# Kernel tuning notes

Hardware: AMD Instinct MI355X
Metric: run time of the kernel (lower is better)

Reference implementation:

```python
"""Two-layer interleaved hybrid trunk for a chunk-causal streaming encoder.

Layer 0: RMSNorm -> differential attention (rotary, block-causal chunk mask) -> residual,
         RMSNorm -> squared-ReLU MLP -> residual.
Layer 1: RMSNorm -> Griffin recurrent block (causal depthwise conv width 4 + RG-LRU) -> residual,
         RMSNorm -> squared-ReLU MLP -> residual.
Final RMSNorm.

Input  x: (BATCH, SEQ, D_MODEL) float32
Output  : (BATCH, SEQ, D_MODEL)
"""
import math
import jax, jax.numpy as jnp
from jax import lax

D_MODEL = 1024
BATCH = 8
SEQ = 4096
DEPTH = 2

CHUNK = 64
Q_BLOCK = 128
N_MIXERS = 2
ATTN_HEADS = 8
ATTN_HEAD_DIM = D_MODEL // (2 * ATTN_HEADS)
ATTN_V_DIM = 2 * ATTN_HEAD_DIM
ROPE_THETA = 10000.0
LAMBDA_STD = 0.1
D_RNN = D_MODEL
RG_BLOCK = 256
RG_HEADS = D_RNN // RG_BLOCK
CONV_WIDTH = 4
RG_C = 8.0
D_FF = 4 * D_MODEL
NORM_EPS = 1e-6
SUBLN_EPS = 1e-5


def rmsnorm(x, g, eps=NORM_EPS):
    xf = x.astype(jnp.float32)
    y = xf * lax.rsqrt(jnp.mean(xf * xf, axis=-1, keepdims=True) + eps)
    return (y * g.astype(jnp.float32)).astype(x.dtype)


def rope(t, positions):
    d = t.shape[-1]
    inv_freq = 1.0 / (ROPE_THETA ** (jnp.arange(0, d, 2, dtype=jnp.float32) / d))
    ang = positions.astype(jnp.float32)[:, None] * inv_freq[None, :]
    cos = jnp.cos(ang)[:, None, None, :]
    sin = jnp.sin(ang)[:, None, None, :]
    tf = t.astype(jnp.float32)
    t1, t2 = tf[..., : d // 2], tf[..., d // 2:]
    out = jnp.concatenate([t1 * cos - t2 * sin, t2 * cos + t1 * sin], axis=-1)
    return out.astype(t.dtype)


def diff_attention(h, w_qkv, w_o, lq1, lk1, lq2, lk2, subln_g, lambda_init):
    B, S, _ = h.shape
    H, d = ATTN_HEADS, ATTN_HEAD_DIM
    qkv = h @ w_qkv
    q, k, v = jnp.split(qkv, 3, axis=-1)
    positions = jnp.arange(S, dtype=jnp.int32)
    q = rope(q.reshape(B, S, H, 2, d), positions) * (d ** -0.5)
    k = rope(k.reshape(B, S, H, 2, d), positions)
    v = v.reshape(B, S, H, ATTN_V_DIM)
    lam = (jnp.exp(jnp.sum(lq1.astype(jnp.float32) * lk1.astype(jnp.float32)))
           - jnp.exp(jnp.sum(lq2.astype(jnp.float32) * lk2.astype(jnp.float32)))
           + lambda_init)
    n_blk = S // Q_BLOCK
    q_blocks = q.reshape(B, n_blk, Q_BLOCK, H, 2, d).transpose(1, 0, 2, 3, 4, 5)
    k_chunk = jnp.arange(S) // CHUNK

    def one_block(args):
        qb, bi = args
        q_chunk = (bi * Q_BLOCK + jnp.arange(Q_BLOCK)) // CHUNK
        allowed = k_chunk[None, :] <= q_chunk[:, None]
        s = jnp.einsum('bqhcd,bkhcd->bhcqk', qb, k).astype(jnp.float32)
        s = jnp.where(allowed[None, None, None], s, -jnp.inf)
        p = jax.nn.softmax(s, axis=-1)
        a = p[:, :, 0] - lam * p[:, :, 1]
        return jnp.einsum('bhqk,bkhe->bqhe', a.astype(v.dtype), v)

    o = lax.map(one_block, (q_blocks, jnp.arange(n_blk)))
    o = o.transpose(1, 0, 2, 3, 4).reshape(B, S, H, ATTN_V_DIM)
    o = rmsnorm(o, subln_g, SUBLN_EPS) * (1.0 - lambda_init)
    return o.reshape(B, S, H * ATTN_V_DIM) @ w_o


def causal_depthwise_conv(x, w, b):
    S = x.shape[1]
    xp = jnp.pad(x, ((0, 0), (CONV_WIDTH - 1, 0), (0, 0)))
    y = sum(xp[:, j:j + S] * w[j] for j in range(CONV_WIDTH))
    return y + b


def _lru_combine(left, right):
    a1, b1 = left
    a2, b2 = right
    return a1 * a2, a2 * b1 + b2


def recurrent_block(h, w_x, w_y, conv_w, conv_b, w_a, b_a, w_i, b_i, lam_param, w_o):
    B, S, _ = h.shape
    gate_branch = jax.nn.gelu(h @ w_y)
    xb = causal_depthwise_conv(h @ w_x, conv_w, conv_b)
    xg = xb.reshape(B, S, RG_HEADS, RG_BLOCK)
    r = jax.nn.sigmoid((jnp.einsum('bsnc,ncd->bsnd', xg, w_a).reshape(B, S, D_RNN) + b_a).astype(jnp.float32))
    i = jax.nn.sigmoid((jnp.einsum('bsnc,ncd->bsnd', xg, w_i).reshape(B, S, D_RNN) + b_i).astype(jnp.float32))
    log_a = -RG_C * r * jax.nn.softplus(-lam_param.astype(jnp.float32))
    a = jnp.exp(log_a)
    mult = jnp.sqrt(-jnp.expm1(2.0 * log_a))
    u = mult * (i * xb.astype(jnp.float32))
    _, hs = lax.associative_scan(_lru_combine, (a, u), axis=1)
    return (hs.astype(h.dtype) * gate_branch) @ w_o


def sqrelu_mlp(h, w1, w2):
    return jnp.square(jax.nn.relu(h @ w1)) @ w2


def setup_inputs(seed: int = 0) -> dict:
    key = jax.random.key(seed)
    ks = iter(jax.random.split(key, 32))
    n_attn = (DEPTH + 1) // 2
    n_rec = DEPTH // 2
    f32 = jnp.float32

    def nrm(shape, fan_in):
        return jax.random.normal(next(ks), shape, f32) * (fan_in ** -0.5)

    def gain(shape):
        return 1.0 + 0.02 * jax.random.normal(next(ks), shape, f32)

    x = jax.random.normal(next(ks), (BATCH, SEQ, D_MODEL), f32)
    mix_norm_g = gain((DEPTH, D_MODEL))
    mlp_norm_g = gain((DEPTH, D_MODEL))
    attn_w_qkv = nrm((n_attn, D_MODEL, 3 * D_MODEL), D_MODEL)
    attn_w_o = nrm((n_attn, ATTN_HEADS * ATTN_V_DIM, D_MODEL), ATTN_HEADS * ATTN_V_DIM)
    attn_lq1 = LAMBDA_STD * jax.random.normal(next(ks), (n_attn, ATTN_HEAD_DIM), f32)
    attn_lk1 = LAMBDA_STD * jax.random.normal(next(ks), (n_attn, ATTN_HEAD_DIM), f32)
    attn_lq2 = LAMBDA_STD * jax.random.normal(next(ks), (n_attn, ATTN_HEAD_DIM), f32)
    attn_lk2 = LAMBDA_STD * jax.random.normal(next(ks), (n_attn, ATTN_HEAD_DIM), f32)
    attn_subln_g = gain((n_attn, ATTN_V_DIM))
    rec_w_x = nrm((n_rec, D_MODEL, D_RNN), D_MODEL)
    rec_w_y = nrm((n_rec, D_MODEL, D_RNN), D_MODEL)
    rec_conv_w = nrm((n_rec, CONV_WIDTH, D_RNN), CONV_WIDTH)
    rec_conv_b = 0.01 * jax.random.normal(next(ks), (n_rec, D_RNN), f32)
    rec_w_a = nrm((n_rec, RG_HEADS, RG_BLOCK, RG_BLOCK), RG_BLOCK)
    rec_b_a = 0.01 * jax.random.normal(next(ks), (n_rec, D_RNN), f32)
    rec_w_i = nrm((n_rec, RG_HEADS, RG_BLOCK, RG_BLOCK), RG_BLOCK)
    rec_b_i = 0.01 * jax.random.normal(next(ks), (n_rec, D_RNN), f32)
    u = jax.random.uniform(next(ks), (n_rec, D_RNN), f32, 0.9, 0.999)
    a_base = u ** (1.0 / RG_C)
    rec_lambda = jnp.log(a_base) - jnp.log1p(-a_base)
    rec_w_o = nrm((n_rec, D_RNN, D_MODEL), D_RNN)
    mlp_w1 = nrm((DEPTH, D_MODEL, D_FF), D_MODEL)
    mlp_w2 = nrm((DEPTH, D_FF, D_MODEL), D_FF)
    final_norm_g = gain((D_MODEL,))
    return {"x": x, "mix_norm_g": mix_norm_g, "mlp_norm_g": mlp_norm_g,
            "attn_w_qkv": attn_w_qkv, "attn_w_o": attn_w_o,
            "attn_lq1": attn_lq1, "attn_lk1": attn_lk1, "attn_lq2": attn_lq2, "attn_lk2": attn_lk2,
            "attn_subln_g": attn_subln_g,
            "rec_w_x": rec_w_x, "rec_w_y": rec_w_y, "rec_conv_w": rec_conv_w, "rec_conv_b": rec_conv_b,
            "rec_w_a": rec_w_a, "rec_b_a": rec_b_a, "rec_w_i": rec_w_i, "rec_b_i": rec_b_i,
            "rec_lambda": rec_lambda, "rec_w_o": rec_w_o,
            "mlp_w1": mlp_w1, "mlp_w2": mlp_w2, "final_norm_g": final_norm_g}


def reference(x, mix_norm_g, mlp_norm_g, attn_w_qkv, attn_w_o, attn_lq1, attn_lk1, attn_lq2, attn_lk2,
              attn_subln_g, rec_w_x, rec_w_y, rec_conv_w, rec_conv_b, rec_w_a, rec_b_a, rec_w_i, rec_b_i,
              rec_lambda, rec_w_o, mlp_w1, mlp_w2, final_norm_g):
    for layer in range(DEPTH):
        h = rmsnorm(x, mix_norm_g[layer])
        j = layer // N_MIXERS
        if layer % N_MIXERS == 0:
            lambda_init = 0.8 - 0.6 * math.exp(-0.3 * layer)
            x = x + diff_attention(h, attn_w_qkv[j], attn_w_o[j], attn_lq1[j], attn_lk1[j],
                                   attn_lq2[j], attn_lk2[j], attn_subln_g[j], lambda_init)
        else:
            x = x + recurrent_block(h, rec_w_x[j], rec_w_y[j], rec_conv_w[j], rec_conv_b[j],
                                    rec_w_a[j], rec_b_a[j], rec_w_i[j], rec_b_i[j],
                                    rec_lambda[j], rec_w_o[j])
        x = x + sqrelu_mlp(rmsnorm(x, mlp_norm_g[layer]), mlp_w1[layer], mlp_w2[layer])
    return rmsnorm(x, final_norm_g)
```

## Files before the change

kernel.hip:

```cpp
#include <hip/hip_runtime.h>
#include <stdint.h>
#include <cstdio>

#define LAS __attribute__((address_space(3)))
typedef unsigned short bf16_t;
typedef float f32x4 __attribute__((ext_vector_type(4)));
typedef unsigned u32x4 __attribute__((ext_vector_type(4)));
typedef unsigned u32x2 __attribute__((ext_vector_type(2)));

constexpr int BATCH = 8, SEQ = 4096, DM = 1024, FF = 4096, M = BATCH * SEQ;
constexpr int NH = 8;
constexpr float NORM_EPS = 1e-6f, SUBLN_EPS = 1e-5f;
constexpr float LAMBDA_INIT = 0.2f;
constexpr float C2 = 0.18033688011112042f;

constexpr size_t MiB = 1u << 20;
constexpr size_t WS_CTL = 0, CTL_ZERO_BYTES = 2 * MiB;
constexpr size_t WS_SSQ = 1 * MiB;
constexpr size_t WS_PAR = 2 * MiB;
constexpr size_t WS_ROPE = 3 * MiB;
constexpr size_t WS_WQKV = 4 * MiB, WS_WO = 10 * MiB, WS_W1 = 12 * MiB  , WS_W2 = 28 * MiB  , WS_WYX = 44 * MiB, WS_WG = 48 * MiB, WS_WRO = 49 * MiB;
constexpr size_t WS_XB = 52 * MiB;
constexpr size_t WS_R = 116 * MiB;
constexpr size_t WS_Q = WS_R, WS_K = WS_R + 64 * MiB, WS_V = WS_R + 128 * MiB, WS_H = WS_R;
constexpr size_t WS_Y = WS_R, WS_XC = WS_R + 64 * MiB, WS_XP = WS_R + 128 * MiB, WS_LAU = WS_R + 128 * MiB;
constexpr size_t WS_END = WS_R + 256 * MiB;

struct Params { const float* in[23]; float* out; unsigned char* ws; };

enum { I_X = 0, I_MIXG, I_MLPG, I_WQKV, I_WO, I_LQ1, I_LK1, I_LQ2, I_LK2, I_SUBG, I_RWX, I_RWY, I_CONVW, I_CONVB, I_RWA, I_RBA, I_RWI, I_RBI, I_RLAM, I_RWO, I_W1, I_W2, I_FING };

__device__ __forceinline__ float bf2f(unsigned b) { return __uint_as_float(b << 16); }
__device__ __forceinline__ unsigned f2bf(float f) { unsigned u = __float_as_uint(f); return (u + 0x7fffu + ((u >> 16) & 1u)) >> 16; }
__device__ __forceinline__ unsigned pk2(float lo, float hi) { return f2bf(lo) | (f2bf(hi) << 16); }
__device__ __forceinline__ u32x4 pk8(f32x4 a, f32x4 b) { u32x4 w; w.x = pk2(a[0], a[1]); w.y = pk2(a[2], a[3]); w.z = pk2(b[0], b[1]); w.w = pk2(b[2], b[3]); return w; }
__device__ __forceinline__ void unpk8(u32x4 w, float* f) { f[0] = bf2f(w.x & 0xffffu); f[1] = bf2f(w.x >> 16); f[2] = bf2f(w.y & 0xffffu); f[3] = bf2f(w.y >> 16);
    f[4] = bf2f(w.z & 0xffffu); f[5] = bf2f(w.z >> 16); f[6] = bf2f(w.w & 0xffffu); f[7] = bf2f(w.w >> 16); }
__device__ __forceinline__ float wave_sum(float v) {
#pragma unroll
    for (int o = 1; o < 64; o <<= 1) v += __shfl_xor(v, o);
    return v;
}
__device__ __forceinline__ float sigmoidf_(float x) { return 1.0f / (1.0f + __expf(-x)); }
__device__ __forceinline__ float gelu_tanh(float x) { const float z = 0.7978845608028654f * (x + 0.044715f * x * x * x); return x / (1.0f + __expf(-2.0f * z)); }

__device__ __forceinline__ int rope_phys(int d) { return d < 32 ? 8 * (d >> 2) + (d & 3) : 8 * ((d - 32) >> 2) + 4 + (d & 3); }

__device__ const double INV_FREQ[32] = {1.0, 0.7498942093324559, 0.5623413251903491, 0.4216965034285822, 0.31622776601683794, 0.23713737056616552, 0.1778279410038923, 0.1333521432163324, 0.1,
    0.07498942093324558, 0.05623413251903491, 0.042169650342858224, 0.03162277660168379, 0.023713737056616554, 0.01778279410038923, 0.01333521432163324, 0.01, 0.007498942093324558,
    0.005623413251903491, 0.004216965034285823, 0.0031622776601683794, 0.0023713737056616554, 0.0017782794100389228, 0.001333521432163324, 0.001, 0.0007498942093324559,
    0.0005623413251903491, 0.00042169650342858224, 0.00031622776601683794, 0.00023713737056616554, 0.00017782794100389227, 0.0001333521432163324};

__device__ __forceinline__ void sincos_d(double ang, float& s, float& c) {
    const double k = __builtin_rint(ang * 0.6366197723675814);
    const double r = ang - k * 1.5707963267948966;
    const double r2 = r * r;
    double sp = -1.0 / 1307674368000.0; sp = sp * r2 + 1.0 / 6227020800.0; sp = sp * r2 - 1.0 / 39916800.0; sp = sp * r2 + 1.0 / 362880.0; sp = sp * r2 - 1.0 / 5040.0; sp = sp * r2 + 1.0 / 120.0; sp = sp * r2 - 1.0 / 6.0; sp = sp * r2 + 1.0;
    const double sn = sp * r;
    double cp = 1.0 / 87178291200.0; cp = cp * r2 - 1.0 / 479001600.0; cp = cp * r2 + 1.0 / 3628800.0; cp = cp * r2 - 1.0 / 40320.0; cp = cp * r2 + 1.0 / 720.0; cp = cp * r2 - 1.0 / 24.0; cp = cp * r2 + 0.5; const double cs = 1.0 - cp * r2;
    const int q = ((int)k) & 3;
    const double ss = (q == 0) ? sn : (q == 1) ? cs : (q == 2) ? -sn : -cs;
    const double cc = (q == 0) ? cs : (q == 1) ? -sn : (q == 2) ? -cs : sn;
    s = (float)ss; c = (float)cc;
}

template <class RowMap>
__device__ __forceinline__ void tr_item(const float* W, int N, int K, bf16_t* WT, const float* g, LAS float* scr, int item, int lane, RowMap rm) {
    const int nblk = N / 32, kb = item / nblk, nb = item % nblk, k0 = 64 * kb, n0 = 32 * nb;
#pragma unroll 8
    for (int i = 0; i < 32; ++i) { const int kk = 2 * i + (lane >> 5); float v = W[(size_t)(k0 + kk) * N + n0 + (lane & 31)]; if (g) v *= g[k0 + kk]; scr[kk * 33 + (lane & 31)] = v; }
    asm volatile("s_waitcnt lgkmcnt(0)" ::: "memory");
    const int c = lane & 7;
#pragma unroll
    for (int j = 0; j < 4; ++j) { const int n = (lane >> 3) + 8 * j; const LAS float* s = scr + (8 * c) * 33 + n;
        u32x4 o; o.x = pk2(s[0 * 33], s[1 * 33]); o.y = pk2(s[2 * 33], s[3 * 33]); o.z = pk2(s[4 * 33], s[5 * 33]); o.w = pk2(s[6 * 33], s[7 * 33]);
        *(u32x4*)(WT + (size_t)rm(n0 + n) * K + k0 + 8 * c) = o; }
    asm volatile("s_waitcnt lgkmcnt(0)" ::: "memory");
}
struct MapId { int base; __device__ __forceinline__ int operator()(int n) const { return base + n; } };
struct MapQKV { __device__ __forceinline__ int operator()(int n) const { return n < 2048 ? (n & ~63) + rope_phys(n & 63) : n; } };
struct MapGate { int base; __device__ __forceinline__ int operator()(int d) const { return base + 8 * (d >> 2) + (d & 3); } };

__device__ __forceinline__ void prologue_work(const Params& p, int gw, int nw, int lane, LAS float* scr) {
    unsigned char* ws = p.ws;
    constexpr int IT_QKV = 16 * 96, IT_SQ = 16 * 32, IT_W1 = 16 * 128, IT_W2 = 64 * 32, IT_G = 4 * 8;
    constexpr int NIT = IT_QKV + IT_SQ + 2 * IT_W1 + 2 * IT_W2 + 2 * IT_SQ + 8 * IT_G + IT_SQ;
    for (int it = gw; it < NIT; it += nw) {
        int r = it;
        if (r < IT_QKV) { tr_item(p.in[I_WQKV], 3072, 1024, (bf16_t*)(ws + WS_WQKV), p.in[I_MIXG], scr, r, lane, MapQKV{}); continue; } r -= IT_QKV;
        if (r < IT_SQ) { tr_item(p.in[I_WO], 1024, 1024, (bf16_t*)(ws + WS_WO), nullptr, scr, r, lane, MapId{0}); continue; } r -= IT_SQ;
        if (r < 2 * IT_W1) { const int l = r / IT_W1; tr_item(p.in[I_W1] + (size_t)l * 1024 * 4096, 4096, 1024, (bf16_t*)(ws + WS_W1 + l * 8 * MiB), p.in[I_MLPG] + l * 1024, scr, r % IT_W1, lane, MapId{0}); continue; } r -= 2 * IT_W1;
        if (r < 2 * IT_W2) { const int l = r / IT_W2; tr_item(p.in[I_W2] + (size_t)l * 1024 * 4096, 1024, 4096, (bf16_t*)(ws + WS_W2 + l * 8 * MiB), nullptr, scr, r % IT_W2, lane, MapId{0}); continue; } r -= 2 * IT_W2;
        if (r < IT_SQ) { tr_item(p.in[I_RWY], 1024, 1024, (bf16_t*)(ws + WS_WYX), p.in[I_MIXG] + 1024, scr, r, lane, MapId{0}); continue; } r -= IT_SQ;
        if (r < IT_SQ) { tr_item(p.in[I_RWX], 1024, 1024, (bf16_t*)(ws + WS_WYX), p.in[I_MIXG] + 1024, scr, r, lane, MapId{1024}); continue; } r -= IT_SQ;
        if (r < 8 * IT_G) { const int w = r / IT_G, grp = w & 3, isi = w >> 2;
            tr_item(p.in[isi ? I_RWI : I_RWA] + (size_t)grp * 65536, 256, 256, (bf16_t*)(ws + WS_WG), nullptr, scr, r % IT_G, lane, MapGate{grp * 512 + isi * 4}); continue; } r -= 8 * IT_G;
        tr_item(p.in[I_RWO], 1024, 1024, (bf16_t*)(ws + WS_WRO), nullptr, scr, r, lane, MapId{0});
    }
    float* par = (float*)(ws + WS_PAR);
    float* cosT = (float*)(ws + WS_ROPE); float* sinT = cosT + 4096 * 32;
    for (int e = gw * 64 + lane; e < 4096 * 32; e += nw * 64) { const int pos = e >> 5, i = e & 31; float s, c; sincos_d((double)pos * INV_FREQ[i], s, c); cosT[e] = c; sinT[e] = s; }
    for (int c = gw * 64 + lane; c < 1024; c += nw * 64) {
        const float x = -p.in[I_RLAM][c]; const float z = __expf(-fabsf(x));
        const float l1p = (z < 0.02f) ? z * (1.0f + z * (-0.5f + z * (0.33333333f + z * (-0.25f + z * 0.2f)))) : __logf(1.0f + z);
        par[256 + c] = 8.0f * (fmaxf(x, 0.f) + l1p);
    }
    if (gw == 0) { float a = p.in[I_LQ1][lane] * p.in[I_LK1][lane], b = p.in[I_LQ2][lane] * p.in[I_LK2][lane]; a = wave_sum(a); b = wave_sum(b);
        if (lane == 0) par[0] = expf(a) - expf(b) + LAMBDA_INIT; }
    bf16_t* XB = (bf16_t*)(ws + WS_XB); float* ssq0 = (float*)(ws + WS_SSQ);
    for (int m = gw; m < M; m += nw) {
        const f32x4* xr = (const f32x4*)(p.in[I_X] + (size_t)m * DM) + lane; float s = 0.f;
        u32x2* o8 = (u32x2*)(XB + (size_t)m * DM) + lane;
#pragma unroll
        for (int j = 0; j < 4; ++j) { const f32x4 v = xr[64 * j]; s += (v.x * v.x + v.y * v.y) + (v.z * v.z + v.w * v.w); u32x2 w; w.x = pk2(v.x, v.y); w.y = pk2(v.z, v.w); o8[64 * j] = w; }
        s = wave_sum(s); if (lane == 0) ssq0[m] = s;
    }
}

struct EpiQKV {
    const float* ssq; const float* cosT; const float* sinT; bf16_t* Q;
    struct Ctx { float rs; int pos; };
    __device__ __forceinline__ Ctx row(int r) const { Ctx c; c.rs = rsqrtf(ssq[r] * (1.0f / DM) + NORM_EPS); c.pos = r & (SEQ - 1); return c; }
    __device__ __forceinline__ float apply(const Ctx& c, int r, int c0, f32x4 lo, f32x4 hi) const {
        lo = lo * c.rs; hi = hi * c.rs;
        const int sec = c0 >> 10, cc = c0 & 1023;
        if (sec < 2) { const int g = (c0 & 63) >> 3; const f32x4 cs = *(const f32x4*)(cosT + c.pos * 32 + 4 * g), sn = *(const f32x4*)(sinT + c.pos * 32 + 4 * g);
            f32x4 nlo = lo * cs - hi * sn, nhi = hi * cs + lo * sn; if (sec == 0) { nlo = nlo * C2; nhi = nhi * C2; } lo = nlo; hi = nhi; }
        *(u32x4*)(Q + (size_t)sec * ((size_t)M * DM) + (size_t)r * DM + cc) = pk8(lo, hi);
        return 0.f;
    }
    __device__ __forceinline__ void row_end(int, float) const {}
    static constexpr bool HAS_ROW_END = false;
};
struct EpiRes {
    const float* xin; float* xout; bf16_t* XB; float* ssq;
    struct Ctx { int dummy; };
    __device__ __forceinline__ Ctx row(int) const { return Ctx{0}; }
    __device__ __forceinline__ float apply(const Ctx&, int r, int c0, f32x4 lo, f32x4 hi) const {
        const size_t off = (size_t)r * DM + c0;
        const f32x4 a = *(const f32x4*)(xin + off) + lo, b = *(const f32x4*)(xin + off + 4) + hi;
        *(f32x4*)(xout + off) = a; *(f32x4*)(xout + off + 4) = b;
        if (XB) *(u32x4*)(XB + off) = pk8(a, b);
        return (a[0] * a[0] + a[1] * a[1]) + (a[2] * a[2] + a[3] * a[3]) + (b[0] * b[0] + b[1] * b[1]) + (b[2] * b[2] + b[3] * b[3]);
    }
    __device__ __forceinline__ void row_end(int r, float s) const { if (ssq) atomicAdd(ssq + r, s); }
    static constexpr bool HAS_ROW_END = true;
};
struct EpiUp {
    const float* ssq; bf16_t* H;
    struct Ctx { float rs; };
    __device__ __forceinline__ Ctx row(int r) const { return Ctx{rsqrtf(ssq[r] * (1.0f / DM) + NORM_EPS)}; }
    __device__ __forceinline__ float apply(const Ctx& c, int r, int c0, f32x4 lo, f32x4 hi) const {
        lo = lo * c.rs; hi = hi * c.rs;
#pragma unroll
        for (int j = 0; j < 4; ++j) { const float a = fmaxf(lo[j], 0.f), b = fmaxf(hi[j], 0.f); lo[j] = a * a; hi[j] = b * b; }
        *(u32x4*)(H + (size_t)r * FF + c0) = pk8(lo, hi); return 0.f;
    }
    __device__ __forceinline__ void row_end(int, float) const {}
    static constexpr bool HAS_ROW_END = false;
};
struct EpiRecIn {
    const float* ssq; bf16_t* Y; bf16_t* XP;
    struct Ctx { float rs; };
    __device__ __forceinline__ Ctx row(int r) const { return Ctx{rsqrtf(ssq[r] * (1.0f / DM) + NORM_EPS)}; }
    __device__ __forceinline__ float apply(const Ctx& c, int r, int c0, f32x4 lo, f32x4 hi) const {
        lo = lo * c.rs; hi = hi * c.rs;
        if (c0 < 1024) {
#pragma unroll
            for (int j = 0; j < 4; ++j) { lo[j] = gelu_tanh(lo[j]); hi[j] = gelu_tanh(hi[j]); }
            *(u32x4*)(Y + (size_t)r * DM + c0) = pk8(lo, hi);
        } else *(u32x4*)(XP + (size_t)r * DM + (c0 - 1024)) = pk8(lo, hi);
        return 0.f;
    }
    __device__ __forceinline__ void row_end(int, float) const {}
    static constexpr bool HAS_ROW_END = false;
};
struct EpiGates {
    const float* ba; const float* bi; const float* sp8; const bf16_t* XC; bf16_t* LAU;
    struct Ctx { int dummy; };
    __device__ __forceinline__ Ctx row(int) const { return Ctx{0}; }
    __device__ __forceinline__ float apply(const Ctx&, int r, int c0, f32x4 lo, f32x4 hi) const {
        const int grp = c0 >> 9, q = (c0 & 511) >> 3, ch = grp * 256 + 4 * q;
        const f32x4 b_a = *(const f32x4*)(ba + ch), b_i = *(const f32x4*)(bi + ch), sp = *(const f32x4*)(sp8 + ch);
        const u32x2 xw = *(const u32x2*)(XC + (size_t)r * DM + ch);
        const float xc[4] = {bf2f(xw.x & 0xffffu), bf2f(xw.x >> 16), bf2f(xw.y & 0xffffu), bf2f(xw.y >> 16)};
        unsigned w[4];
#pragma unroll
        for (int j = 0; j < 4; ++j) {
            const float rg = sigmoidf_(lo[j] + b_a[j]), ig = sigmoidf_(hi[j] + b_i[j]);
            const float la = -rg * sp[j];
            const float t = 2.0f * la;
            const float om = (t > -0.05f) ? -t * (1.0f + t * (0.5f + t * (0.16666667f + t * 0.041666668f))) : 1.0f - __expf(t);
            const float u = sqrtf(fmaxf(om, 0.f)) * ig * xc[j];
            w[j] = pk2(la, u);
        }
        u32x4 o; o.x = w[0]; o.y = w[1]; o.z = w[2]; o.w = w[3];
        *(u32x4*)(LAU + ((size_t)r * DM + ch) * 2) = o; return 0.f;
    }
    __device__ __forceinline__ void row_end(int, float) const {}
    static constexpr bool HAS_ROW_END = false;
};

__global__ void __launch_bounds__(256) k_prologue(Params p) {
    __shared__ float scr[4][64 * 33];
    const int lane = threadIdx.x & 63, wave = threadIdx.x >> 6;
    prologue_work(p, blockIdx.x * 4 + wave, gridDim.x * 4, lane, (LAS float*)&scr[wave][0]);
}

template <class Epi>
__global__ void __launch_bounds__(256) k_gemm_naive(const bf16_t* A, int lda, const bf16_t* Bt, int ldb, int K, int agrp, Epi epi) {
    __shared__ float As[32][68]; __shared__ float Bs[32][132];
    const int tid = threadIdx.x, tx = tid & 15, ty = tid >> 4;
    const int n0 = blockIdx.x * 128, m0 = blockIdx.y * 64;
    const int acol = agrp ? (n0 >> 9) * 256 : 0;
    float acc[4][8];
#pragma unroll
    for (int i = 0; i < 4; ++i)
#pragma unroll
        for (int j = 0; j < 8; ++j) acc[i][j] = 0.f;
    for (int k0 = 0; k0 < K; k0 += 32) {
        { const int row = tid >> 2, kc = (tid & 3) * 8; float f[8]; unpk8(*(const u32x4*)(A + (size_t)(m0 + row) * lda + acol + k0 + kc), f);
#pragma unroll
          for (int e = 0; e < 8; ++e) As[kc + e][row] = f[e]; }
#pragma unroll
        for (int j = 0; j < 2; ++j) { const int idx = tid + 256 * j, row = idx >> 2, kc = (idx & 3) * 8; float f[8]; unpk8(*(const u32x4*)(Bt + (size_t)(n0 + row) * ldb + k0 + kc), f);
#pragma unroll
          for (int e = 0; e < 8; ++e) Bs[kc + e][row] = f[e]; }
        __syncthreads();
#pragma unroll 4
        for (int k = 0; k < 32; ++k) {
            const f32x4 a = *(const f32x4*)&As[k][ty * 4]; const f32x4 b0 = *(const f32x4*)&Bs[k][tx * 8], b1 = *(const f32x4*)&Bs[k][tx * 8 + 4];
#pragma unroll
            for (int i = 0; i < 4; ++i) {
#pragma unroll
                for (int j = 0; j < 4; ++j) { acc[i][j] += a[i] * b0[j]; acc[i][4 + j] += a[i] * b1[j]; } }
        }
        __syncthreads();
    }
#pragma unroll
    for (int i = 0; i < 4; ++i) { const int r = m0 + ty * 4 + i; const typename Epi::Ctx c = epi.row(r);
        const float s = epi.apply(c, r, n0 + tx * 8, (f32x4){acc[i][0], acc[i][1], acc[i][2], acc[i][3]}, (f32x4){acc[i][4], acc[i][5], acc[i][6], acc[i][7]});
        if (Epi::HAS_ROW_END) epi.row_end(r, s); }
}

constexpr int ATN_LDS = (64 * 129 * 2 + 64 * 128 + 2 * 64 * 65 + 256) * 4;
static_assert(ATN_LDS <= 135168, "simple attention scratch must stay below the LDS control words");
__global__ void __launch_bounds__(256) k_attn_naive(Params p) {
    extern __shared__ __attribute__((aligned(16))) float sm[];
    float* Qs = sm; float* Ks = Qs + 64 * 129; float* Vs = Ks + 64 * 129; float* Ss = Vs + 64 * 128; float* scl = Ss + 2 * 64 * 65; float* linv = scl + 128;
    const int tid = threadIdx.x;
    const int wg = blockIdx.x; const int qc = 63 - (wg >> 6), bh = wg & 63, b = bh >> 3, h = bh & 7;
    const bf16_t* Qg = (const bf16_t*)(p.ws + WS_Q); const bf16_t* Kg = (const bf16_t*)(p.ws + WS_K); const bf16_t* Vg = (const bf16_t*)(p.ws + WS_V);
    bf16_t* Og = (bf16_t*)(p.ws + WS_Q);
    const float lam = ((const float*)(p.ws + WS_PAR))[0];
    const size_t rowq = (size_t)b * SEQ + qc * 64;
#pragma unroll
    for (int i = 0; i < 4; ++i) { const int idx = tid + 256 * i, row = idx >> 4, pc = idx & 15; float f[8]; unpk8(*(const u32x4*)(Qg + (rowq + row) * DM + h * 128 + pc * 8), f);
#pragma unroll
        for (int e = 0; e < 8; ++e) Qs[row * 129 + pc * 8 + e] = f[e]; }
    const int r = tid >> 2, part = tid & 3;
    float o1[32], o2[32];
#pragma unroll
    for (int j = 0; j < 32; ++j) { o1[j] = 0.f; o2[j] = 0.f; }
    float mrun = -INFINITY, lrun = 0.f;
    for (int jt = 0; jt <= qc; ++jt) {
        const size_t rowk = (size_t)b * SEQ + jt * 64;
        __syncthreads();
#pragma unroll
        for (int i = 0; i < 4; ++i) { const int idx = tid + 256 * i, row = idx >> 4, pc = idx & 15; float f[8];
            unpk8(*(const u32x4*)(Kg + (rowk + row) * DM + h * 128 + pc * 8), f);
#pragma unroll
            for (int e = 0; e < 8; ++e) Ks[row * 129 + pc * 8 + e] = f[e];
            unpk8(*(const u32x4*)(Vg + (rowk + row) * DM + h * 128 + pc * 8), f);
#pragma unroll
            for (int e = 0; e < 8; ++e) Vs[row * 128 + pc * 8 + e] = f[e]; }
        __syncthreads();
#pragma unroll
        for (int c = 0; c < 2; ++c) {
            float acc[16];
#pragma unroll
            for (int kk = 0; kk < 16; ++kk) acc[kk] = 0.f;
            for (int d = 0; d < 64; ++d) { const float qv = Qs[r * 129 + c * 64 + d];
#pragma unroll
                for (int kk = 0; kk < 16; ++kk) acc[kk] += qv * Ks[(part * 16 + kk) * 129 + c * 64 + d]; }
#pragma unroll
            for (int kk = 0; kk < 16; ++kk) Ss[(c * 64 + r) * 65 + part * 16 + kk] = acc[kk];
        }
        __syncthreads();
        if (tid < 128) { float* s = Ss + tid * 65; float mx = -INFINITY;
            for (int k = 0; k < 64; ++k) mx = fmaxf(mx, s[k]);
            const float mn = fmaxf(mrun, mx), sc = exp2f(mrun - mn); float sum = 0.f;
            for (int k = 0; k < 64; ++k) { const float e = exp2f(s[k] - mn); s[k] = e; sum += e; }
            lrun = lrun * sc + sum; mrun = mn; scl[tid] = sc; }
        __syncthreads();
        { const float s1 = scl[r], s2 = scl[64 + r];
#pragma unroll
          for (int j = 0; j < 32; ++j) { o1[j] *= s1; o2[j] *= s2; }
          for (int k = 0; k < 64; ++k) { const float p1 = Ss[r * 65 + k], p2 = Ss[(64 + r) * 65 + k];
#pragma unroll
              for (int j4 = 0; j4 < 8; ++j4) { const f32x4 v = *(const f32x4*)&Vs[k * 128 + part * 32 + 4 * j4];
#pragma unroll
                  for (int e = 0; e < 4; ++e) { o1[4 * j4 + e] += p1 * v[e]; o2[4 * j4 + e] += p2 * v[e]; } } } }
    }
    __syncthreads();
    if (tid < 128) linv[tid] = 1.0f / lrun;
    __syncthreads();
    { const float i1 = linv[r], i2 = linv[64 + r] * lam; float ss = 0.f;
#pragma unroll
      for (int j = 0; j < 32; ++j) { o1[j] = o1[j] * i1 - o2[j] * i2; ss += o1[j] * o1[j]; }
      ss += __shfl_xor(ss, 1); ss += __shfl_xor(ss, 2);
      const float rn = rsqrtf(ss * (1.0f / 128.0f) + SUBLN_EPS) * (1.0f - LAMBDA_INIT);
      const float* g = p.in[I_SUBG] + part * 32;
      bf16_t* orow = Og + (rowq + r) * DM + h * 128 + part * 32;
#pragma unroll
      for (int j8 = 0; j8 < 4; ++j8) { f32x4 a, bq;
#pragma unroll
          for (int e = 0; e < 4; ++e) { a[e] = o1[8 * j8 + e] * rn * g[8 * j8 + e]; bq[e] = o1[8 * j8 + 4 + e] * rn * g[8 * j8 + 4 + e]; }
          *(u32x4*)(orow + 8 * j8) = pk8(a, bq); } }
}

__global__ void __launch_bounds__(256) k_conv(Params p) {
    const bf16_t* XP = (const bf16_t*)(p.ws + WS_XP); bf16_t* XC = (bf16_t*)(p.ws + WS_XC);
    const float* cw = p.in[I_CONVW]; const float* cb = p.in[I_CONVB];
    for (size_t i = (size_t)blockIdx.x * 256 + threadIdx.x; i < (size_t)M * 128; i += (size_t)gridDim.x * 256) {
        const int row = (int)(i >> 7), c = (int)(i & 127) * 8, t = row & (SEQ - 1);
        float acc[8];
#pragma unroll
        for (int e = 0; e < 8; ++e) acc[e] = cb[c + e];
#pragma unroll
        for (int j = 0; j < 4; ++j) { const int tt = t - 3 + j; if (tt >= 0) { float f[8]; unpk8(*(const u32x4*)(XP + (size_t)(row - 3 + j) * DM + c), f);
#pragma unroll
            for (int e = 0; e < 8; ++e) acc[e] += cw[j * DM + c + e] * f[e]; } }
        *(u32x4*)(XC + (size_t)row * DM + c) = pk8((f32x4){acc[0], acc[1], acc[2], acc[3]}, (f32x4){acc[4], acc[5], acc[6], acc[7]});
    }
}

__global__ void __launch_bounds__(256) k_scan_naive(Params p) {
    const unsigned* LAU = (const unsigned*)(p.ws + WS_LAU); bf16_t* Y = (bf16_t*)(p.ws + WS_Y);
    const int id = blockIdx.x * 256 + threadIdx.x; const int b = id >> 10, c = id & 1023;
    float h = 0.f;
    const size_t base = (size_t)b * SEQ * DM + c;
#pragma unroll 8
    for (int t = 0; t < SEQ; ++t) { const unsigned w = LAU[base + (size_t)t * DM]; const float la = bf2f(w & 0xffffu), u = bf2f(w >> 16);
        h = __expf(la) * h + u; const float y = bf2f(Y[base + (size_t)t * DM]); Y[base + (size_t)t * DM] = (bf16_t)f2bf(h * y); }
}

__global__ void __launch_bounds__(256) k_final_norm(Params p) {
    const int lane = threadIdx.x & 63; const int gw = blockIdx.x * 4 + (threadIdx.x >> 6), nw = gridDim.x * 4;
    const f32x4* g4 = (const f32x4*)p.in[I_FING] + lane;
    for (int m = gw; m < M; m += nw) { f32x4* xr = (f32x4*)(p.out + (size_t)m * DM) + lane; f32x4 v[4]; float s = 0.f;
#pragma unroll
        for (int j = 0; j < 4; ++j) { v[j] = xr[64 * j]; s += (v[j].x * v[j].x + v[j].y * v[j].y) + (v[j].z * v[j].z + v[j].w * v[j].w); }
        const float rs = rsqrtf(wave_sum(s) * (1.0f / DM) + NORM_EPS);
#pragma unroll
        for (int j = 0; j < 4; ++j) xr[64 * j] = v[j] * rs * g4[64 * j]; }
}


namespace pg8 {
#define PG8_LAS __attribute__((address_space(3)))
typedef short bf16x8 __attribute__((ext_vector_type(8)));
constexpr int BM = 256, BK = 64, HALF = 128, HTB = HALF * BK * 2  , STAGE_BYTES = 8 * HTB, NXCD = 8, WGM = 8;
__host__ __device__ __forceinline__ int lds_byte(int r, int c) { const int st = (r >> 4) * 2 + (c >> 5), rr = r & 15, cc = c & 31, ob = rr * 64 + cc * 2; return st * 1024 + (ob ^ (((ob >> 9) & 1) << 5)); }
__host__ __device__ __forceinline__ void stage_rc(int b, int& R, int& C) { const int st = b / 1024, sb = b % 1024, swz = sb ^ (((sb >> 9) & 1) << 5); R = (st >> 1) * 16 + swz / 64; C = (st & 1) * 32 + (swz % 64) / 2; }
__host__ __device__ __forceinline__ int perm32(int rho) { const int n = rho >> 4, i = rho & 15; return 8 * (i >> 2) + 4 * n + (i & 3); }
struct Unit { int pm, pn; };
struct Gemm { const bf16_t* A; const bf16_t* Bt; int M, N, K, lda, ldb, agrp; };
struct StaticOrder {
    int nM, nN, nwg, G, c;
    __host__ __device__ void init(int M, int N, int G_, int c_) { nM = M / BM; nN = N / BM; nwg = nM * nN; G = G_; c = c_; }
    __host__ __device__ bool next(int i, Unit& u) const {
        const long L = (long)i * G + c; if (L >= nwg) return false;
        int wgid = (int)L; { const int q = nwg / NXCD, r = nwg % NXCD, xcd = wgid % NXCD, off = wgid / NXCD; wgid = (xcd < r ? xcd * (q + 1) : r * (q + 1) + (xcd - r) * q) + off; }
        const int nig = WGM * nN, gid = wgid / nig, fm = gid * WGM, gsz = (nM - fm) < WGM ? (nM - fm) : WGM;
        u.pm = fm + ((wgid % nig) % gsz); u.pn = (wgid % nig) / gsz; return true;
    }
    __device__ __forceinline__ void a_ready(const Unit&) const {}
    __device__ __forceinline__ void done(const Unit&) const {}
};
template <class E8> struct EpiAdapt {
    static constexpr bool PERM = true, AFTER_DRAIN = false; E8 e;
    __device__ __forceinline__ void operator()(const f32x4 (&acc)[2][2][4][2], const Unit& u, int wr, int wc, int fr, int fq) const {
#pragma unroll
        for (int ai = 0; ai < 2; ++ai)
#pragma unroll
            for (int m = 0; m < 4; ++m) { const int row = u.pm * BM + ai * HALF + wr * 64 + m * 16 + fr; const typename E8::Ctx cx = e.row(row); float s = 0.f;
#pragma unroll
                for (int bj = 0; bj < 2; ++bj) s += e.apply(cx, row, u.pn * BM + bj * HALF + wc * 32 + 8 * fq, acc[ai][bj][m][0], acc[ai][bj][m][1]);
                if (E8::HAS_ROW_END) { s += __shfl_xor(s, 16); s += __shfl_xor(s, 32); if (fq == 0) e.row_end(row, s); } }
    }
};
template <class Epi, class Sched, bool ALIGN_EPI = false, bool SP2 = false>
__device__ __forceinline__ void gemm_phase(PG8_LAS unsigned char* lds, const Gemm g, const Sched& S, const Epi& E) {
    const int tid = threadIdx.x, wid = __builtin_amdgcn_readfirstlane(tid >> 6), lane = tid & 63, wr = wid >> 2, wc = wid & 3, fr = lane & 15, fq = lane >> 4;
    const int K = g.K, nt = K / BK;
    unsigned voffA[2], voffB[2];
#pragma unroll
    for (int i = 0; i < 2; ++i) { int R, C; stage_rc(tid * 16 + i * 8192, R, C); const int Rb = Epi::PERM ? ((R & ~31) + perm32(R & 31)) : R;
        voffA[i] = (unsigned)(R * g.lda + C) * 2u; voffB[i] = (unsigned)(Rb * g.ldb + C) * 2u; }
    const size_t kstep = (size_t)(BK * 2);
    const size_t hstepA = (size_t)HALF * g.lda * 2, hstepB = (size_t)HALF * g.ldb * 2;
    const size_t tstepA = 2 * hstepA, tstepB = 2 * hstepB;
#define PG8_ABASE(un) ((const char*)g.A + (size_t)(un).pm * tstepA + (g.agrp ? (size_t)((un).pn >> 1) * 512 : (size_t)0))
    const unsigned ldsw = (unsigned)wid * 1024u;
    const int aoff = lds_byte(wr * 64 + fr, fq * 8), boff = lds_byte(wc * 32 + fr, fq * 8);
#define PG8_SA(b, h) (((b) * 2 + (h)) * HTB)
#define PG8_SB(b, h) ((4 + (b) * 2 + (h)) * HTB)
#define PG8_STAGE(bufoff, gbase, voff) do { _Pragma("unroll") for (int _i = 0; _i < 2; ++_i) \
        __builtin_amdgcn_global_load_lds((const unsigned*)((const char*)(gbase) + (voff)[_i]), (PG8_LAS unsigned*)(lds + (bufoff) + ldsw + _i * 8192), 16, 0, 0); } while (0)
#define PG8_LDA(dst, b, h) do { _Pragma("unroll") for (int m = 0; m < 4; ++m) _Pragma("unroll") for (int k = 0; k < 2; ++k) dst[m][k] = *(const PG8_LAS bf16x8*)(lds + PG8_SA(b, h) + aoff + m * 2048 + k * 1024); } while (0)
#define PG8_LDB(dst, b, h) do { _Pragma("unroll") for (int n = 0; n < 2; ++n) _Pragma("unroll") for (int k = 0; k < 2; ++k) dst[n][k] = *(const PG8_LAS bf16x8*)(lds + PG8_SB(b, h) + boff + n * 2048 + k * 1024); } while (0)
#define PG8_MMA(ai, bj, At, Bt) do { __builtin_amdgcn_s_setprio(1); _Pragma("unroll") for (int m = 0; m < 4; ++m) _Pragma("unroll") for (int n = 0; n < 2; ++n) _Pragma("unroll") for (int k = 0; k < 2; ++k) \
        acc[ai][bj][m][n] = __builtin_amdgcn_mfma_f32_16x16x32_bf16(Bt[n][k], At[m][k], acc[ai][bj][m][n], 0, 0, 0); __builtin_amdgcn_s_setprio(0); } while (0)
#define PG8_WAIT_V(n) asm volatile("s_waitcnt vmcnt(" #n ")" ::: "memory")
#define PG8_WAIT_L(n) asm volatile("s_waitcnt lgkmcnt(" #n ")" ::: "memory")
#define PG8_BAR __builtin_amdgcn_s_barrier()
#define PG8_SCHED __builtin_amdgcn_sched_barrier(0)
    Unit cur, nxt; int ui = 0;
    if (!S.next(0, cur)) return;
    f32x4 acc[2][2][4][2];
#pragma unroll
    for (int a = 0; a < 2; ++a)
#pragma unroll
        for (int b = 0; b < 2; ++b)
#pragma unroll
            for (int m = 0; m < 4; ++m)
#pragma unroll
                for (int n = 0; n < 2; ++n) acc[a][b][m][n] = (f32x4){0.f, 0.f, 0.f, 0.f};
    bf16x8 At[4][2], B0[2][2], B1[2][2];
    const char* cA = PG8_ABASE(cur); const char* cB = (const char*)g.Bt + (size_t)cur.pn * tstepB;
    S.a_ready(cur);
    if constexpr (SP2) {
        PG8_STAGE(PG8_SB(0, 0), cB, voffB); PG8_STAGE(PG8_SB(0, 1), cB + hstepB, voffB); PG8_STAGE(PG8_SA(0, 0), cA, voffA); PG8_STAGE(PG8_SA(0, 1), cA + hstepA, voffA);
        if (wr == 1) PG8_BAR;
        PG8_WAIT_V(2); PG8_BAR;
        PG8_STAGE(PG8_SB(1, 0), cB + kstep, voffB); PG8_STAGE(PG8_SA(1, 0), cA + kstep, voffA); PG8_STAGE(PG8_SB(1, 1), cB + hstepB + kstep, voffB);
        PG8_WAIT_V(6); PG8_BAR;
    } else {
        PG8_STAGE(PG8_SB(0, 0), cB, voffB); PG8_STAGE(PG8_SA(0, 0), cA, voffA); PG8_STAGE(PG8_SB(0, 1), cB + hstepB, voffB); PG8_STAGE(PG8_SA(0, 1), cA + hstepA, voffA);
        if (wr == 1) PG8_BAR;
        PG8_WAIT_V(4); PG8_BAR;
        PG8_STAGE(PG8_SB(1, 0), cB + kstep, voffB); PG8_STAGE(PG8_SA(1, 0), cA + kstep, voffA); PG8_STAGE(PG8_SB(1, 1), cB + hstepB + kstep, voffB);
        PG8_WAIT_V(6); PG8_BAR;
    }
    for (;;) {
        const bool has_next = S.next(ui + 1, nxt);
        const char* nA = has_next ? PG8_ABASE(nxt) : cA; const char* nB = has_next ? (const char*)g.Bt + (size_t)nxt.pn * tstepB : cB;
        for (int t = 0; t < nt; t += 2) {
            const bool last = (t == nt - 2);
            const char* a1 = cA + (size_t)(t + 1) * kstep;
            const char* a2 = last ? nA : cA + (size_t)(t + 2) * kstep; const char* b2 = last ? nB : cB + (size_t)(t + 2) * kstep;
            const char* a3 = a2 + kstep; const char* b3 = b2 + kstep;
            if (last && has_next) S.a_ready(nxt);
            if constexpr (SP2) {
            PG8_LDB(B0, 0, 0); PG8_LDB(B1, 0, 1); PG8_SCHED; PG8_LDA(At, 0, 0); PG8_STAGE(PG8_SA(1, 1), a1 + hstepA, voffA);
            PG8_WAIT_V(8); PG8_WAIT_L(0); PG8_BAR; PG8_MMA(0, 0, At, B0); PG8_MMA(0, 1, At, B1); PG8_BAR; PG8_SCHED;
            PG8_LDA(At, 0, 1); PG8_STAGE(PG8_SB(0, 0), b2, voffB); PG8_STAGE(PG8_SB(0, 1), b2 + hstepB, voffB); PG8_STAGE(PG8_SA(0, 0), a2, voffA);
            PG8_WAIT_V(8); PG8_WAIT_L(0); PG8_BAR; PG8_MMA(1, 0, At, B0); PG8_MMA(1, 1, At, B1); PG8_BAR; PG8_SCHED;
            PG8_LDB(B0, 1, 0); PG8_LDB(B1, 1, 1); PG8_SCHED; PG8_LDA(At, 1, 0); PG8_STAGE(PG8_SA(0, 1), a2 + hstepA, voffA);
            PG8_WAIT_V(8); PG8_WAIT_L(0); PG8_BAR; PG8_MMA(0, 0, At, B0); PG8_MMA(0, 1, At, B1); PG8_BAR; PG8_SCHED;
            PG8_LDA(At, 1, 1); PG8_STAGE(PG8_SB(1, 0), b3, voffB); PG8_STAGE(PG8_SB(1, 1), b3 + hstepB, voffB); PG8_STAGE(PG8_SA(1, 0), a3, voffA);
            PG8_WAIT_V(8); PG8_WAIT_L(0); PG8_BAR; PG8_MMA(1, 0, At, B0); PG8_MMA(1, 1, At, B1); PG8_BAR; PG8_SCHED;
            } else {
            PG8_LDB(B0, 0, 0); PG8_SCHED; PG8_LDA(At, 0, 0); PG8_STAGE(PG8_SA(1, 1), a1 + hstepA, voffA);
            PG8_WAIT_L(8); PG8_BAR; PG8_WAIT_L(0); PG8_MMA(0, 0, At, B0); PG8_BAR; PG8_SCHED;
            PG8_LDB(B1, 0, 1); PG8_STAGE(PG8_SB(0, 0), b2, voffB);
            PG8_BAR; PG8_WAIT_L(0); PG8_MMA(0, 1, At, B1); PG8_BAR;
            PG8_LDA(At, 0, 1); PG8_STAGE(PG8_SA(0, 0), a2, voffA);
            PG8_BAR; PG8_WAIT_L(0); PG8_MMA(1, 0, At, B0); PG8_BAR; PG8_SCHED;
            PG8_STAGE(PG8_SB(0, 1), b2 + hstepB, voffB);
            PG8_WAIT_V(6); PG8_BAR; PG8_MMA(1, 1, At, B1); PG8_BAR;
            PG8_LDB(B0, 1, 0); PG8_SCHED; PG8_LDA(At, 1, 0); PG8_STAGE(PG8_SA(0, 1), a2 + hstepA, voffA);
            PG8_WAIT_L(8); PG8_BAR; PG8_WAIT_L(0); PG8_MMA(0, 0, At, B0); PG8_BAR; PG8_SCHED;
            PG8_LDB(B1, 1, 1); PG8_STAGE(PG8_SB(1, 0), b3, voffB);
            PG8_BAR; PG8_WAIT_L(0); PG8_MMA(0, 1, At, B1); PG8_BAR;
            PG8_LDA(At, 1, 1); PG8_STAGE(PG8_SA(1, 0), a3, voffA);
            PG8_BAR; PG8_WAIT_L(0); PG8_MMA(1, 0, At, B0); PG8_BAR; PG8_SCHED;
            PG8_STAGE(PG8_SB(1, 1), b3 + hstepB, voffB);
            PG8_WAIT_V(6); PG8_BAR; PG8_MMA(1, 1, At, B1); PG8_BAR;
            }
        }
        if constexpr (ALIGN_EPI) { if (wr == 0) PG8_BAR; }
        if constexpr (!Epi::AFTER_DRAIN) { E(acc, cur, wr, wc, fr, fq); S.done(cur); }
        if (!has_next) break;
#pragma unroll
        for (int a = 0; a < 2; ++a)
#pragma unroll
            for (int b = 0; b < 2; ++b)
#pragma unroll
                for (int m = 0; m < 4; ++m)
#pragma unroll
                    for (int n = 0; n < 2; ++n) acc[a][b][m][n] = (f32x4){0.f, 0.f, 0.f, 0.f};
        cur = nxt; cA = nA; cB = nB; ++ui;
        if constexpr (ALIGN_EPI) { if (wr == 1) PG8_BAR; }
    }
    PG8_WAIT_V(0);
    if constexpr (!ALIGN_EPI) { if (wr == 0) PG8_BAR; }
    PG8_BAR;
    if constexpr (Epi::AFTER_DRAIN) { E.fused(acc, cur, wr, wc, fr, fq, lds, wid, lane); S.done(cur); }
#undef PG8_SA
#undef PG8_SB
#undef PG8_STAGE
#undef PG8_LDA
#undef PG8_LDB
#undef PG8_MMA
#undef PG8_WAIT_V
#undef PG8_WAIT_L
#undef PG8_BAR
#undef PG8_SCHED
#undef PG8_ABASE
}
}

constexpr int NWAVES = 8;
constexpr int RING_BYTES = 131072, LDSCTL_OFF = 135168, MISC_OFF = LDSCTL_OFF + 320, LDS_BYTES = 147456;
constexpr int CW_BAR = 4096;
constexpr int NPH = 14;
#define GAS __attribute__((address_space(1)))
typedef GAS unsigned gu32;
#define RLX_AGENT __ATOMIC_RELAXED, __HIP_MEMORY_SCOPE_AGENT
#define XB_TMO      128
#define XB_XCNT(j)  (256  + 64 * (j))
#define XB_XSUB(j)  (1280 + 64 * (j))
#define XB_XGEN(j)  (2304 + 64 * (j))
#define XB_TOP      3328
#define XB_TOPGEN   3392
#define XCD_BAR_WORDS 3456
#define XB_SPIN_CAP (1u << 18)

__device__ __forceinline__ unsigned xb_ld(unsigned* p)              { return __hip_atomic_load(p, __ATOMIC_RELAXED, __HIP_MEMORY_SCOPE_AGENT); }
__device__ __forceinline__ unsigned xb_add(unsigned* p, unsigned v) { return __hip_atomic_fetch_add(p, v, __ATOMIC_RELAXED, __HIP_MEMORY_SCOPE_AGENT); }
__device__ __forceinline__ unsigned xb_xcc_id() { return (unsigned)__builtin_amdgcn_s_getreg((3 << 11) | 20) & 0xFu; }
#define XB_SPIN(cond, bar) do { unsigned _sp = 0; while (cond) { __builtin_amdgcn_s_sleep(1); \
    if ((++_sp & 255u) == 0u) { if (xb_ld(&(bar)[XB_TMO])) break; if (_sp > XB_SPIN_CAP) { atomicAdd(&(bar)[XB_TMO], 1u); break; } } } } while (0)

struct XcdBarrier {
    unsigned* bar; unsigned x;
    volatile LAS unsigned* st;
};

__device__ __forceinline__ XcdBarrier xcd_barrier_post(unsigned* bar, volatile LAS unsigned* st) {
    XcdBarrier b; b.bar = bar; b.x = xb_xcc_id(); b.st = st;
    if (threadIdx.x == 0) (void)xb_add(&bar[XB_XCNT(b.x)], 1u);
    return b;
}
__device__ __forceinline__ void xcd_barrier_complete(unsigned* bar, unsigned x, unsigned& nloc, unsigned& nx) {
    const unsigned G = gridDim.x * gridDim.y * gridDim.z;
    unsigned sum, cnt, mine, sp = 0u;
    for (;;) {
        sum = 0u; cnt = 0u; mine = 0u;
#pragma unroll
        for (unsigned j = 0; j < 16; ++j) { const unsigned c = xb_ld(&bar[XB_XCNT(j)]); sum += c; cnt += (c > 0u) ? 1u : 0u; mine = (j == x) ? c : mine; }
        if (sum == G) break;
        __builtin_amdgcn_s_sleep(1);
        if ((++sp & 255u) == 0u) { if (xb_ld(&bar[XB_TMO])) break; if (sp > XB_SPIN_CAP) { atomicAdd(&bar[XB_TMO], 1u); break; } }
    }
    nloc = mine > 0u ? mine : 1u; nx = cnt > 0u ? cnt : 1u;
}

__device__ __forceinline__ void xcd_barrier(const XcdBarrier& b) {
    asm volatile("s_waitcnt vmcnt(0)" ::: "memory");
    __syncthreads();
    if (threadIdx.x == 0) {
        unsigned* bar = b.bar;
        __builtin_amdgcn_s_waitcnt(0);
        unsigned nloc = b.st[0], nx = b.st[1];
        if (nloc == 0u) { xcd_barrier_complete(bar, b.x, nloc, nx); b.st[0] = nloc; b.st[1] = nx; }
        const unsigned old = xb_add(&bar[XB_XSUB(b.x)], 1u);
        const unsigned gen = old / nloc;
        if (old + 1u == (gen + 1u) * nloc) {
            __builtin_amdgcn_fence(__ATOMIC_RELEASE, "agent");
            asm volatile("s_waitcnt vmcnt(0)" ::: "memory");
            const unsigned og = xb_add(&bar[XB_TOP], 1u);
            const unsigned tg = og / nx;
            if (og + 1u == (tg + 1u) * nx) xb_add(&bar[XB_TOPGEN], 1u);
            else XB_SPIN(xb_ld(&bar[XB_TOPGEN]) == tg, bar);
            __builtin_amdgcn_fence(__ATOMIC_ACQUIRE, "agent");
            xb_add(&bar[XB_XGEN(b.x)], 1u);
            asm volatile("s_waitcnt vmcnt(0)" ::: "memory");
        } else {
            XB_SPIN(xb_ld(&bar[XB_XGEN(b.x)]) == gen, bar);
            __builtin_amdgcn_fence(__ATOMIC_ACQUIRE, "agent");
            asm volatile("s_waitcnt vmcnt(0)" ::: "memory");
        }
    }
    __syncthreads();
}


namespace attn {
using bf16x8 = __attribute__((ext_vector_type(8))) short;
using s16x4 = __attribute__((ext_vector_type(4))) short;
using f32x16 = __attribute__((ext_vector_type(16))) float;
typedef short v4i16_t __attribute__((ext_vector_type(4)));
typedef __attribute__((address_space(3))) const char* lds_cptr;
constexpr int SLOTB = 16384, NSLOT = 3;
constexpr int LDS_K = 0, LDS_V = NSLOT * SLOTB, LDS_WS = 2 * NSLOT * SLOTB, LDS_END = LDS_WS + 8 * 256;
constexpr int STG_ROW = 132;
#ifndef ATTN_THR
#define ATTN_THR 8
#endif
__device__ __forceinline__ int crow(int r, int hi) { return (r & 3) + 8 * (r >> 2) + 4 * hi; }
#define SBAR() __builtin_amdgcn_sched_barrier(0)
#define WAIT_BAR(N) asm volatile("s_waitcnt vmcnt(" #N ") lgkmcnt(0)\n\ts_barrier" ::: "memory")
__device__ __forceinline__ void glds16(const void* gsrc, unsigned lds_dst) { unsigned keep;
    asm volatile("s_mov_b32 %0, m0\n\ts_mov_b32 m0, %2\n\ts_nop 0\n\tglobal_load_lds_dwordx4 %1, off\n\ts_mov_b32 m0, %0" : "=&s"(keep) : "v"(gsrc), "s"(lds_dst) : "memory"); }
typedef float f32x2_t __attribute__((ext_vector_type(2))); typedef __bf16 bf16x2_t __attribute__((ext_vector_type(2)));
__device__ __forceinline__ unsigned cvtpk(float lo, float hi) { f32x2_t v = {lo, hi}; bf16x2_t b = __builtin_convertvector(v, bf16x2_t); return __builtin_bit_cast(unsigned, b); }
__device__ __forceinline__ s16x4 vtr(lds_cptr p) { return __builtin_bit_cast(s16x4, __builtin_amdgcn_ds_read_tr16_b64_v4i16((__attribute__((address_space(3))) v4i16_t*)p)); }
__device__ __forceinline__ bf16x8 ldk(lds_cptr p) { return *(const __attribute__((address_space(3))) bf16x8*)p; }
__device__ __forceinline__ float swapmax(float m) { auto rr = __builtin_amdgcn_permlane32_swap(__float_as_uint(m), __float_as_uint(m), false, false); return __builtin_fmaxf(__uint_as_float(rr[0]), __uint_as_float(rr[1])); }
__device__ __forceinline__ float swapsum(float m) { auto rr = __builtin_amdgcn_permlane32_swap(__float_as_uint(m), __float_as_uint(m), false, false); return __uint_as_float(rr[0]) + __uint_as_float(rr[1]); }

__device__ __forceinline__ void attn_unit(int b, int h, int j, const bf16_t* Q, const bf16_t* __restrict__ K, const bf16_t* __restrict__ V, bf16_t* O, const float* subg, float lam, LAS unsigned char* shm) {
    const int tid = threadIdx.x, lane = tid & 63, r32 = lane & 31, hi = lane >> 5; const int wid = __builtin_amdgcn_readfirstlane(tid >> 6);
    const int rg = wid >> 1, c = wid & 1;
    const size_t rowbase = (size_t)b * SEQ; const int q0 = j * 128;
    const int NT = 2 * j + 2;
    const int NTW = 2 * j + 1 + (rg >> 1);
    const bf16_t* Qw = Q + (rowbase + q0 + rg * 32) * DM + h * 128 + c * 64;
    const char* Kh = (const char*)(K + rowbase * DM + h * 128); const char* Vh = (const char*)(V + rowbase * DM + h * 128);
    const unsigned lds0 = (unsigned)(uintptr_t)shm;
    LAS float* wsf = (LAS float*)(shm + LDS_WS) + wid * 64;
    const char* ksrc[2]; const char* vsrc[2];
#pragma unroll
    for (int i = 0; i < 2; ++i) { const int p = 2 * wid + i, key = 4 * p + (lane >> 4), ch = (lane & 15) ^ (key & 15); ksrc[i] = Kh + (size_t)key * (DM * 2) + ch * 16;
        const int d0 = p >> 2, kg = p & 3, vkey = 16 * kg + (lane >> 2); vsrc[i] = Vh + (size_t)vkey * (DM * 2) + d0 * 64 + (lane & 3) * 16; }
    const unsigned kdst = lds0 + LDS_K + wid * 2048, vdst = lds0 + LDS_V + wid * 2048;
#define DMA_K(t, slot) do { glds16(ksrc[0] + (size_t)(t) * (64 * DM * 2), (unsigned)__builtin_amdgcn_readfirstlane(kdst + (slot))); glds16(ksrc[1] + (size_t)(t) * (64 * DM * 2), (unsigned)__builtin_amdgcn_readfirstlane(kdst + (slot) + 1024)); } while (0)
#define DMA_V(t, slot) do { glds16(vsrc[0] + (size_t)(t) * (64 * DM * 2), (unsigned)__builtin_amdgcn_readfirstlane(vdst + (slot))); glds16(vsrc[1] + (size_t)(t) * (64 * DM * 2), (unsigned)__builtin_amdgcn_readfirstlane(vdst + (slot) + 1024)); } while (0)
    const lds_cptr shm3 = (lds_cptr)shm;
    const int kch = ((8 * c + hi) ^ (r32 & 15)) * 16;
    const lds_cptr kp0 = shm3 + LDS_K + r32 * 256;
    const lds_cptr vp0 = shm3 + LDS_V + ((lane >> 4) & 1) * 32 + (lane & 3) * 8 + (4 * hi + ((lane & 15) >> 2)) * 64;
#define KFR(slot, kb, ks) ldk(kp0 + (slot) + (kb) * 8192 + (kch ^ ((ks) * 32)))
    DMA_K(0, 0); DMA_V(0, 0); DMA_K(1, SLOTB);
    bf16x8 qr[4];
#pragma unroll
    for (int ks = 0; ks < 4; ++ks) qr[ks] = *reinterpret_cast<const bf16x8*>(&Qw[(size_t)r32 * DM + ks * 16 + hi * 8]);
    if (2 < NT) DMA_K(2, 2 * SLOTB);
    float mhat = 0.f, l_reg = 0.f; f32x16 o[4];
#pragma unroll
    for (int d = 0; d < 4; ++d) o[d] = f32x16{};
    bool resc = false;
    f32x16 C0, C1;
    u32x4 pw0, pw1, pw2, pw3;
    bf16x8 kf[8];
    int sl_prev = 0, sl_cur = 0, sl_next = SLOTB;
#define ROT() do { sl_prev = sl_cur; sl_cur = sl_next; sl_next = (sl_next == (NSLOT - 1) * SLOTB) ? 0 : sl_next + SLOTB; } while (0)
#define RESC() do { if (resc) { asm volatile("s_waitcnt lgkmcnt(0)" ::: "memory"); \
        _Pragma("unroll") for (int d_ = 0; d_ < 4; ++d_) _Pragma("unroll") for (int r = 0; r < 16; ++r) o[d_][r] *= wsf[crow(r, hi)]; } } while (0)
#define PKW(P, B) cvtpk(P[B], P[B + 1])
#define PAF(k) __builtin_bit_cast(bf16x8, pw##k)
#define PIN(x) asm volatile("" : "+v"(x))
#define MX3(a, b, c) __builtin_fmaxf(__builtin_fmaxf((a), (b)), (c))
#define EX(v) __builtin_amdgcn_exp2f(v)
    WAIT_BAR(0);
    {
#pragma unroll
        for (int i = 0; i < 8; ++i) kf[i] = KFR(0, i >> 2, i & 3);
        C0 = f32x16{}; C1 = f32x16{};
#pragma unroll
        for (int ks = 0; ks < 4; ++ks) { C0 = __builtin_amdgcn_mfma_f32_32x32x16_bf16(kf[ks], qr[ks], C0, 0, 0, 0); C1 = __builtin_amdgcn_mfma_f32_32x32x16_bf16(kf[4 + ks], qr[ks], C1, 0, 0, 0); }
        float a = C0[0];
#pragma unroll
        for (int r = 1; r < 16; ++r) a = __builtin_fmaxf(a, C0[r]);
#pragma unroll
        for (int r = 0; r < 16; ++r) a = __builtin_fmaxf(a, C1[r]);
        const float rm = swapmax(a); mhat = rm; float sacc = 0.f;
#pragma unroll
        for (int r = 0; r < 16; ++r) { C0[r] = EX(C0[r] - rm); C1[r] = EX(C1[r] - rm); sacc += C0[r] + C1[r]; }
        l_reg = sacc;
        pw0 = (u32x4){PKW(C0, 0), PKW(C0, 2), PKW(C0, 4), PKW(C0, 6)}; pw1 = (u32x4){PKW(C0, 8), PKW(C0, 10), PKW(C0, 12), PKW(C0, 14)};
        pw2 = (u32x4){PKW(C1, 0), PKW(C1, 2), PKW(C1, 4), PKW(C1, 6)}; pw3 = (u32x4){PKW(C1, 8), PKW(C1, 10), PKW(C1, 12), PKW(C1, 14)};
    }
    WAIT_BAR(0);
    if (3 < NT) DMA_K(3, 0);
    DMA_V(1, SLOTB);
    ROT();
#pragma unroll
    for (int i = 0; i < 8; ++i) kf[i] = KFR(sl_cur, i >> 2, i & 3);
    WAIT_BAR(4);
    s16x4 vlo[8], vhi[8];
#define VFR(i) (bf16x8){vlo[i][0], vlo[i][1], vlo[i][2], vlo[i][3], vhi[i][0], vhi[i][1], vhi[i][2], vhi[i][3]}
#define VRD(i, d0) do { vlo[i] = vtr(vp_ + ((d0) * 4096 + ((i) & 3) * 1024)); vhi[i] = vtr(vp_ + ((d0) * 4096 + ((i) & 3) * 1024 + 512)); } while (0)
#define GAPA(MF, i, d0) do { VRD(i, d0); SBAR(); MF; SBAR(); } while (0)
#define GAPB(MF, X, B, PWN, W) do { MF; X[B] = EX(X[B]); X[B + 1] = EX(X[B + 1]); sacc += X[B]; sacc += X[B + 1]; PWN[W] = PKW(X, B); PIN(sacc); PIN(PWN); SBAR(); } while (0)
#define KRD(G, i) do { if (G) { kf[i] = KFR(sl_next, (i) >> 2, (i) & 3); SBAR(); } } while (0)
#define STEP(t, GK, GV, GL) do { SBAR(); \
    const lds_cptr vp_ = vp0 + sl_prev; u32x4 pn0, pn1, pn2, pn3; \
    { const float nm_ = -mhat; _Pragma("unroll") for (int r = 0; r < 16; ++r) { C0[r] = nm_; C1[r] = nm_; } } \
    GAPA(C0 = __builtin_amdgcn_mfma_f32_32x32x16_bf16(kf[0], qr[0], C0, 0, 0, 0), 0, 0); \
    GAPA(C1 = __builtin_amdgcn_mfma_f32_32x32x16_bf16(kf[4], qr[0], C1, 0, 0, 0), 4, 1); \
    GAPA(C0 = __builtin_amdgcn_mfma_f32_32x32x16_bf16(kf[1], qr[1], C0, 0, 0, 0), 1, 0); \
    GAPA(C1 = __builtin_amdgcn_mfma_f32_32x32x16_bf16(kf[5], qr[1], C1, 0, 0, 0), 5, 1); \
    GAPA(C0 = __builtin_amdgcn_mfma_f32_32x32x16_bf16(kf[2], qr[2], C0, 0, 0, 0), 2, 0); \
    GAPA(C1 = __builtin_amdgcn_mfma_f32_32x32x16_bf16(kf[6], qr[2], C1, 0, 0, 0), 6, 1); \
    GAPA(C0 = __builtin_amdgcn_mfma_f32_32x32x16_bf16(kf[3], qr[3], C0, 0, 0, 0), 3, 0); \
    GAPA(C1 = __builtin_amdgcn_mfma_f32_32x32x16_bf16(kf[7], qr[3], C1, 0, 0, 0), 7, 1); \
    if (GK) { DMA_K((t) + 3, sl_cur); } if (GV) { DMA_V((t) + 1, sl_next); } \
    { float a = MX3(C0[0], C0[1], C1[0]), b2 = MX3(C0[2], C0[3], C1[1]); a = MX3(a, C1[2], C1[3]); \
      _Pragma("unroll") for (int r = 4; r < 16; r += 4) { a = MX3(a, C0[r], C0[r + 1]); b2 = MX3(b2, C0[r + 2], C0[r + 3]); a = MX3(a, C1[r], C1[r + 1]); b2 = MX3(b2, C1[r + 2], C1[r + 3]); } \
      const float rm = swapmax(__builtin_fmaxf(a, b2)); \
      resc = false; \
      if (__builtin_expect(__any(rm > (float)ATTN_THR), 0)) { const float dl = __builtin_fmaxf(rm, 0.f); mhat += dl; \
        _Pragma("unroll") for (int r = 0; r < 16; ++r) { C0[r] -= dl; C1[r] -= dl; } \
        const float f = __builtin_amdgcn_exp2f(-dl); l_reg *= f; if (hi == 0) wsf[r32] = f; resc = true; } } \
    float sacc = 0.f; \
    SBAR(); \
    GAPB(o[0] = __builtin_amdgcn_mfma_f32_32x32x16_bf16(PAF(0), VFR(0), o[0], 0, 0, 0), C0, 0, pn0, 0);  VRD(0, 2); SBAR(); \
    GAPB(o[1] = __builtin_amdgcn_mfma_f32_32x32x16_bf16(PAF(0), VFR(4), o[1], 0, 0, 0), C0, 2, pn0, 1);  VRD(4, 3); SBAR(); \
    GAPB(o[0] = __builtin_amdgcn_mfma_f32_32x32x16_bf16(PAF(1), VFR(1), o[0], 0, 0, 0), C0, 4, pn0, 2);  VRD(1, 2); SBAR(); \
    GAPB(o[1] = __builtin_amdgcn_mfma_f32_32x32x16_bf16(PAF(1), VFR(5), o[1], 0, 0, 0), C0, 6, pn0, 3);  VRD(5, 3); SBAR(); \
    GAPB(o[0] = __builtin_amdgcn_mfma_f32_32x32x16_bf16(PAF(2), VFR(2), o[0], 0, 0, 0), C0, 8, pn1, 0);  VRD(2, 2); SBAR(); \
    GAPB(o[1] = __builtin_amdgcn_mfma_f32_32x32x16_bf16(PAF(2), VFR(6), o[1], 0, 0, 0), C0, 10, pn1, 1); VRD(6, 3); SBAR(); \
    GAPB(o[0] = __builtin_amdgcn_mfma_f32_32x32x16_bf16(PAF(3), VFR(3), o[0], 0, 0, 0), C0, 12, pn1, 2); VRD(3, 2); SBAR(); \
    GAPB(o[1] = __builtin_amdgcn_mfma_f32_32x32x16_bf16(PAF(3), VFR(7), o[1], 0, 0, 0), C0, 14, pn1, 3); VRD(7, 3); SBAR(); \
    KRD(GL, 0); GAPB(o[2] = __builtin_amdgcn_mfma_f32_32x32x16_bf16(PAF(0), VFR(0), o[2], 0, 0, 0), C1, 0, pn2, 0); \
    KRD(GL, 1); GAPB(o[3] = __builtin_amdgcn_mfma_f32_32x32x16_bf16(PAF(0), VFR(4), o[3], 0, 0, 0), C1, 2, pn2, 1); \
    KRD(GL, 2); GAPB(o[2] = __builtin_amdgcn_mfma_f32_32x32x16_bf16(PAF(1), VFR(1), o[2], 0, 0, 0), C1, 4, pn2, 2); \
    KRD(GL, 3); GAPB(o[3] = __builtin_amdgcn_mfma_f32_32x32x16_bf16(PAF(1), VFR(5), o[3], 0, 0, 0), C1, 6, pn2, 3); \
    KRD(GL, 4); GAPB(o[2] = __builtin_amdgcn_mfma_f32_32x32x16_bf16(PAF(2), VFR(2), o[2], 0, 0, 0), C1, 8, pn3, 0); \
    KRD(GL, 5); GAPB(o[3] = __builtin_amdgcn_mfma_f32_32x32x16_bf16(PAF(2), VFR(6), o[3], 0, 0, 0), C1, 10, pn3, 1); \
    KRD(GL, 6); GAPB(o[2] = __builtin_amdgcn_mfma_f32_32x32x16_bf16(PAF(3), VFR(3), o[2], 0, 0, 0), C1, 12, pn3, 2); \
    KRD(GL, 7); GAPB(o[3] = __builtin_amdgcn_mfma_f32_32x32x16_bf16(PAF(3), VFR(7), o[3], 0, 0, 0), C1, 14, pn3, 3); \
    l_reg += sacc; pw0 = pn0; pw1 = pn1; pw2 = pn2; pw3 = pn3; \
    } while (0)
#define DRAIN(slot) do { const lds_cptr vp_ = vp0 + (slot); \
    _Pragma("unroll") for (int dd = 0; dd < 4; dd += 2) { \
      _Pragma("unroll") for (int i = 0; i < 8; ++i) VRD(i, dd + (i >> 2)); \
      o[dd] = __builtin_amdgcn_mfma_f32_32x32x16_bf16(PAF(0), VFR(0), o[dd], 0, 0, 0); o[dd + 1] = __builtin_amdgcn_mfma_f32_32x32x16_bf16(PAF(0), VFR(4), o[dd + 1], 0, 0, 0); \
      o[dd] = __builtin_amdgcn_mfma_f32_32x32x16_bf16(PAF(1), VFR(1), o[dd], 0, 0, 0); o[dd + 1] = __builtin_amdgcn_mfma_f32_32x32x16_bf16(PAF(1), VFR(5), o[dd + 1], 0, 0, 0); \
      o[dd] = __builtin_amdgcn_mfma_f32_32x32x16_bf16(PAF(2), VFR(2), o[dd], 0, 0, 0); o[dd + 1] = __builtin_amdgcn_mfma_f32_32x32x16_bf16(PAF(2), VFR(6), o[dd + 1], 0, 0, 0); \
      o[dd] = __builtin_amdgcn_mfma_f32_32x32x16_bf16(PAF(3), VFR(3), o[dd], 0, 0, 0); o[dd + 1] = __builtin_amdgcn_mfma_f32_32x32x16_bf16(PAF(3), VFR(7), o[dd + 1], 0, 0, 0); } \
    } while (0)
    int t = 1;
    for (; t + 3 < NT; ++t) { STEP(t, true, true, true); WAIT_BAR(4); RESC(); ROT(); }
    for (; t < NT - 1; ++t) { STEP(t, false, true, true); WAIT_BAR(0); RESC(); ROT(); }
    if (NTW == NT) { STEP(t, false, false, false); RESC(); DRAIN(sl_cur); }
    else DRAIN(sl_prev);
    l_reg = swapsum(l_reg);
    { const float fac = (c == 0 ? 1.0f : lam) / l_reg; if (hi == 0) wsf[32 + r32] = fac; }
    asm volatile("s_waitcnt lgkmcnt(0)" ::: "memory");
#pragma unroll
    for (int r = 0; r < 16; ++r) { const float f = wsf[32 + crow(r, hi)];
#pragma unroll
        for (int d = 0; d < 4; ++d) o[d][r] *= f; }
    WAIT_BAR(0);
    LAS float* stg = (LAS float*)shm + rg * (32 * STG_ROW);
    if (c == 1) {
#pragma unroll
        for (int d = 0; d < 4; ++d)
#pragma unroll
            for (int r = 0; r < 16; ++r) stg[crow(r, hi) * STG_ROW + d * 32 + r32] = o[d][r];
    }
    WAIT_BAR(0);
    if (c == 0) {
#pragma unroll
        for (int d = 0; d < 4; ++d)
#pragma unroll
            for (int r = 0; r < 16; ++r) { LAS float* a = stg + crow(r, hi) * STG_ROW + d * 32 + r32; *a = o[d][r] - *a; }
        asm volatile("s_waitcnt lgkmcnt(0)" ::: "memory");
        const int row = lane >> 1, half = lane & 1;
        const LAS f32x4* src = (const LAS f32x4*)(stg + row * STG_ROW + half * 64);
        f32x4 v[16]; float ss = 0.f;
#pragma unroll
        for (int i = 0; i < 16; ++i) { v[i] = src[i]; ss += (v[i].x * v[i].x + v[i].y * v[i].y) + (v[i].z * v[i].z + v[i].w * v[i].w); }
        ss += __shfl_xor(ss, 1);
        const float rn = rsqrtf(ss * (1.0f / 128.0f) + SUBLN_EPS) * (1.0f - LAMBDA_INIT);
        const f32x4* g4 = (const f32x4*)(subg + half * 64);
        bf16_t* orow = O + (rowbase + q0 + rg * 32 + row) * DM + h * 128 + half * 64;
#pragma unroll
        for (int i = 0; i < 8; ++i) { const f32x4 a = v[2 * i] * rn * g4[2 * i], bq = v[2 * i + 1] * rn * g4[2 * i + 1]; *(u32x4*)(orow + 8 * i) = pk8(a, bq); }
    }
    asm volatile("s_waitcnt vmcnt(0)" ::: "memory");
    WAIT_BAR(0);
#undef DMA_K
#undef DMA_V
#undef KFR
#undef ROT
#undef RESC
#undef PKW
#undef PAF
#undef VFR
#undef PIN
#undef MX3
#undef EX
#undef VRD
#undef GAPA
#undef GAPB
#undef KRD
#undef STEP
#undef DRAIN
}
#undef SBAR
#undef WAIT_BAR
__device__ __forceinline__ void attn_phase(const Params& p, LAS unsigned char* lds, int vcu) {
    const bf16_t* Q = (const bf16_t*)(p.ws + WS_Q); const bf16_t* K = (const bf16_t*)(p.ws + WS_K); const bf16_t* V = (const bf16_t*)(p.ws + WS_V);
    const float lam = ((const float*)(p.ws + WS_PAR))[0];
    const int bh = vcu >> 2, qq = vcu & 3;
    for (int i = 0; i < 8; ++i) { const int s = qq + 4 * (i >> 1); const int j = (i & 1) ? 31 - s : s;
        attn_unit(bh >> 3, bh & 7, j, Q, K, V, (bf16_t*)(p.ws + WS_Q), p.in[I_SUBG], lam, lds); }
}
}

__device__ __forceinline__ void attn_simple_unit(const Params& p, LAS float* sm, int wg) {
    LAS float* Qs = sm; LAS float* Ks = Qs + 64 * 129; LAS float* Vs = Ks + 64 * 129; LAS float* Ss = Vs + 64 * 128; LAS float* scl = Ss + 2 * 64 * 65; LAS float* linv = scl + 128;
    const int tid = threadIdx.x;
    const int qc = 63 - (wg >> 6), bh = wg & 63, b = bh >> 3, h = bh & 7;
    const bf16_t* Qg = (const bf16_t*)(p.ws + WS_Q); const bf16_t* Kg = (const bf16_t*)(p.ws + WS_K); const bf16_t* Vg = (const bf16_t*)(p.ws + WS_V);
    bf16_t* Og = (bf16_t*)(p.ws + WS_Q);
    const float lam = ((const float*)(p.ws + WS_PAR))[0];
    const size_t rowq = (size_t)b * SEQ + qc * 64;
    __syncthreads();
#pragma unroll
    for (int i = 0; i < 2; ++i) { const int idx = tid + 512 * i, row = idx >> 4, pc = idx & 15; float f[8]; unpk8(*(const u32x4*)(Qg + (rowq + row) * DM + h * 128 + pc * 8), f);
#pragma unroll
        for (int e = 0; e < 8; ++e) Qs[row * 129 + pc * 8 + e] = f[e]; }
    const int r = tid >> 3, part = tid & 7;
    float o1[16], o2[16];
#pragma unroll
    for (int j = 0; j < 16; ++j) { o1[j] = 0.f; o2[j] = 0.f; }
    float mrun = -INFINITY, lrun = 0.f;
    for (int jt = 0; jt <= qc; ++jt) {
        const size_t rowk = (size_t)b * SEQ + jt * 64;
        __syncthreads();
#pragma unroll
        for (int i = 0; i < 2; ++i) { const int idx = tid + 512 * i, row = idx >> 4, pc = idx & 15; float f[8];
            unpk8(*(const u32x4*)(Kg + (rowk + row) * DM + h * 128 + pc * 8), f);
#pragma unroll
            for (int e = 0; e < 8; ++e) Ks[row * 129 + pc * 8 + e] = f[e];
            unpk8(*(const u32x4*)(Vg + (rowk + row) * DM + h * 128 + pc * 8), f);
#pragma unroll
            for (int e = 0; e < 8; ++e) Vs[row * 128 + pc * 8 + e] = f[e]; }
        __syncthreads();
#pragma unroll
        for (int c = 0; c < 2; ++c) {
            float acc[8];
#pragma unroll
            for (int kk = 0; kk < 8; ++kk) acc[kk] = 0.f;
            for (int d = 0; d < 64; ++d) { const float qv = Qs[r * 129 + c * 64 + d];
#pragma unroll
                for (int kk = 0; kk < 8; ++kk) acc[kk] += qv * Ks[(part * 8 + kk) * 129 + c * 64 + d]; }
#pragma unroll
            for (int kk = 0; kk < 8; ++kk) Ss[(c * 64 + r) * 65 + part * 8 + kk] = acc[kk];
        }
        __syncthreads();
        if (tid < 128) { LAS float* s = Ss + tid * 65; float mx = -INFINITY;
            for (int k = 0; k < 64; ++k) mx = fmaxf(mx, s[k]);
            const float mn = fmaxf(mrun, mx), sc = exp2f(mrun - mn); float sum = 0.f;
            for (int k = 0; k < 64; ++k) { const float e = exp2f(s[k] - mn); s[k] = e; sum += e; }
            lrun = lrun * sc + sum; mrun = mn; scl[tid] = sc; }
        __syncthreads();
        { const float s1 = scl[r], s2 = scl[64 + r];
#pragma unroll
          for (int j = 0; j < 16; ++j) { o1[j] *= s1; o2[j] *= s2; }
          for (int k = 0; k < 64; ++k) { const float p1 = Ss[r * 65 + k], p2 = Ss[(64 + r) * 65 + k];
#pragma unroll
              for (int j4 = 0; j4 < 4; ++j4) { const f32x4 v = *(const LAS f32x4*)&Vs[k * 128 + part * 16 + 4 * j4];
#pragma unroll
                  for (int e = 0; e < 4; ++e) { o1[4 * j4 + e] += p1 * v[e]; o2[4 * j4 + e] += p2 * v[e]; } } } }
    }
    __syncthreads();
    if (tid < 128) linv[tid] = 1.0f / lrun;
    __syncthreads();
    { const float i1 = linv[r], i2 = linv[64 + r] * lam; float ss = 0.f;
#pragma unroll
      for (int j = 0; j < 16; ++j) { o1[j] = o1[j] * i1 - o2[j] * i2; ss += o1[j] * o1[j]; }
      ss += __shfl_xor(ss, 1); ss += __shfl_xor(ss, 2); ss += __shfl_xor(ss, 4);
      const float rn = rsqrtf(ss * (1.0f / 128.0f) + SUBLN_EPS) * (1.0f - LAMBDA_INIT);
      const float* g = p.in[I_SUBG] + part * 16;
      bf16_t* orow = Og + (rowq + r) * DM + h * 128 + part * 16;
#pragma unroll
      for (int j8 = 0; j8 < 2; ++j8) { f32x4 a, bq;
#pragma unroll
          for (int e = 0; e < 4; ++e) { a[e] = o1[8 * j8 + e] * rn * g[8 * j8 + e]; bq[e] = o1[8 * j8 + 4 + e] * rn * g[8 * j8 + 4 + e]; }
          *(u32x4*)(orow + 8 * j8) = pk8(a, bq); } }
}
__device__ __forceinline__ void conv_phase(const Params& p, size_t gtid, size_t nthreads) {
    const bf16_t* XP = (const bf16_t*)(p.ws + WS_XP); bf16_t* XC = (bf16_t*)(p.ws + WS_XC);
    const float* cw = p.in[I_CONVW]; const float* cb = p.in[I_CONVB];
    for (size_t i = gtid; i < (size_t)M * 128; i += nthreads) {
        const int row = (int)(i >> 7), c = (int)(i & 127) * 8, t = row & (SEQ - 1);
        float acc[8];
#pragma unroll
        for (int e = 0; e < 8; ++e) acc[e] = cb[c + e];
#pragma unroll
        for (int j = 0; j < 4; ++j) { const int tt = t - 3 + j; if (tt >= 0) { float f[8]; unpk8(*(const u32x4*)(XP + (size_t)(row - 3 + j) * DM + c), f);
#pragma unroll
            for (int e = 0; e < 8; ++e) acc[e] += cw[j * DM + c + e] * f[e]; } }
        *(u32x4*)(XC + (size_t)row * DM + c) = pk8((f32x4){acc[0], acc[1], acc[2], acc[3]}, (f32x4){acc[4], acc[5], acc[6], acc[7]});
    }
}
__device__ __forceinline__ void scan_item(const Params& p, LAS float* sm, int item) {
    const unsigned* LAU = (const unsigned*)(p.ws + WS_LAU); bf16_t* Y = (bf16_t*)(p.ws + WS_Y);
    const int tid = threadIdx.x, seg = tid >> 5, ch = tid & 31; const int b = item >> 5, cb = item & 31;
    const size_t base = ((size_t)b * SEQ + (size_t)seg * 256) * DM + cb * 32 + ch;
    float h = 0.f, A = 0.f;
#pragma unroll 8
    for (int t = 0; t < 256; ++t) { const unsigned w = LAU[base + (size_t)t * DM]; const float la = bf2f(w & 0xffffu), u = bf2f(w >> 16); h = __expf(la) * h + u; A += la; }
    __syncthreads();
    sm[tid] = A; sm[512 + tid] = h;
    __syncthreads();
    float carry = 0.f;
    for (int s2 = 0; s2 < seg; ++s2) carry = __expf(sm[s2 * 32 + ch]) * carry + sm[512 + s2 * 32 + ch];
    h = carry;
#pragma unroll 8
    for (int t = 0; t < 256; ++t) { const unsigned w = LAU[base + (size_t)t * DM]; const float la = bf2f(w & 0xffffu), u = bf2f(w >> 16); h = __expf(la) * h + u;
        const float y = bf2f(Y[base + (size_t)t * DM]); Y[base + (size_t)t * DM] = (bf16_t)f2bf(h * y); }
}
__device__ __forceinline__ void final_norm_phase(const Params& p, int gw, int nw, int lane) {
    const f32x4* g4 = (const f32x4*)p.in[I_FING] + lane;
    for (int m = gw; m < M; m += nw) { f32x4* xr = (f32x4*)(p.out + (size_t)m * DM) + lane; f32x4 v[4]; float s = 0.f;
#pragma unroll
        for (int j = 0; j < 4; ++j) { v[j] = xr[64 * j]; s += (v[j].x * v[j].x + v[j].y * v[j].y) + (v[j].z * v[j].z + v[j].w * v[j].w); }
        const float rs = rsqrtf(wave_sum(s) * (1.0f / DM) + NORM_EPS);
#pragma unroll
        for (int j = 0; j < 4; ++j) xr[64 * j] = v[j] * rs * g4[64 * j]; }
}

struct Args { Params p; int ph_lo, ph_hi, li, pad; };
__global__ void __launch_bounds__(NWAVES * 64, 2) mega(Args a) {
    extern __shared__ __attribute__((aligned(16))) unsigned char lds_raw[];
    LAS unsigned char* lds = (LAS unsigned char*)lds_raw;
    volatile LAS unsigned* MISC = (volatile LAS unsigned*)(lds + MISC_OFF);
    const int tid = threadIdx.x, lane = tid & 63, wave = __builtin_amdgcn_readfirstlane(tid >> 6);
    const int G = gridDim.x; const int bx = blockIdx.x; const int vcu = (G % 8 == 0) ? (bx % 8) * (G / 8) + bx / 8 : bx;
    unsigned char* ws = a.p.ws;
    for (int u = tid; u < (LDS_BYTES - LDSCTL_OFF) / 4; u += NWAVES * 64) ((LAS unsigned*)(lds + LDSCTL_OFF))[u] = 0u;
    __syncthreads();
    XcdBarrier bar = xcd_barrier_post((unsigned*)(ws + WS_CTL) + CW_BAR + a.li * XCD_BAR_WORDS, MISC + 8);
    const int lo = a.ph_lo, hi = a.ph_hi;
#define IN(k) (lo <= (k) && (k) < hi)
#define SEAM(k) do { if (IN(k) && IN((k) + 1)) xcd_barrier(bar); } while (0)
    float* ssq = (float*)(ws + WS_SSQ); float* par = (float*)(ws + WS_PAR);
    const float* cosT = (const float*)(ws + WS_ROPE); const float* sinT = cosT + 4096 * 32;
    bf16_t* XB = (bf16_t*)(ws + WS_XB);
#define GEMM_PHASE(ET, EOBJ, AP, LDA, BP, LDB, NN, KK, AGRP) do { pg8::Gemm g{(const bf16_t*)(AP), (const bf16_t*)(BP), M, NN, KK, LDA, LDB, AGRP}; pg8::StaticOrder S; S.init(M, NN, G, bx); \
        pg8::EpiAdapt<ET> E{EOBJ}; pg8::gemm_phase<pg8::EpiAdapt<ET>, pg8::StaticOrder, true, true>(lds, g, S, E); } while (0)
    if (IN(0)) { prologue_work(a.p, vcu * NWAVES + wave, G * NWAVES, lane, (LAS float*)(lds + wave * 16384)); SEAM(0); }
    if (IN(1)) { GEMM_PHASE(EpiQKV, (EpiQKV{ssq, cosT, sinT, (bf16_t*)(ws + WS_Q)}), XB, DM, ws + WS_WQKV, DM, 3072, DM, 0); SEAM(1); }
#if defined(SIMPLE_ATTN)
    if (IN(2)) { for (int wg = bx; wg < 4096; wg += G) attn_simple_unit(a.p, (LAS float*)lds, wg); __syncthreads(); SEAM(2); }
#else
    if (IN(2)) { attn::attn_phase(a.p, lds, vcu); SEAM(2); }
#endif
    if (IN(3)) { GEMM_PHASE(EpiRes, (EpiRes{a.p.in[I_X], a.p.out, XB, ssq + M}), ws + WS_Q, DM, ws + WS_WO, DM, DM, DM, 0); SEAM(3); }
    if (IN(4)) { GEMM_PHASE(EpiUp, (EpiUp{ssq + M, (bf16_t*)(ws + WS_H)}), XB, DM, ws + WS_W1, DM, FF, DM, 0); SEAM(4); }
    if (IN(5)) { GEMM_PHASE(EpiRes, (EpiRes{a.p.out, a.p.out, XB, ssq + 2 * M}), ws + WS_H, FF, ws + WS_W2, FF, DM, FF, 0); SEAM(5); }
    if (IN(6)) { GEMM_PHASE(EpiRecIn, (EpiRecIn{ssq + 2 * M, (bf16_t*)(ws + WS_Y), (bf16_t*)(ws + WS_XP)}), XB, DM, ws + WS_WYX, DM, 2048, DM, 0); SEAM(6); }
    if (IN(7)) { conv_phase(a.p, (size_t)vcu * (NWAVES * 64) + tid, (size_t)G * (NWAVES * 64)); SEAM(7); }
    if (IN(8)) { GEMM_PHASE(EpiGates, (EpiGates{a.p.in[I_RBA], a.p.in[I_RBI], par + 256, (const bf16_t*)(ws + WS_XC), (bf16_t*)(ws + WS_LAU)}), ws + WS_XC, DM, ws + WS_WG, 256, 2048, 256, 1); SEAM(8); }
    if (IN(9)) { for (int it = bx; it < BATCH * 32; it += G) scan_item(a.p, (LAS float*)lds, it); __syncthreads(); SEAM(9); }
    if (IN(10)) { GEMM_PHASE(EpiRes, (EpiRes{a.p.out, a.p.out, XB, ssq + 3 * M}), ws + WS_Y, DM, ws + WS_WRO, DM, DM, DM, 0); SEAM(10); }
    if (IN(11)) { GEMM_PHASE(EpiUp, (EpiUp{ssq + 3 * M, (bf16_t*)(ws + WS_H)}), XB, DM, ws + WS_W1 + 8 * MiB, DM, FF, DM, 0); SEAM(11); }
    if (IN(12)) { GEMM_PHASE(EpiRes, (EpiRes{a.p.out, a.p.out, nullptr, nullptr}), ws + WS_H, FF, ws + WS_W2 + 8 * MiB, FF, DM, FF, 0); SEAM(12); }
    if (IN(13)) { final_norm_phase(a.p, vcu * NWAVES + wave, G * NWAVES, lane); }
#undef IN
#undef SEAM
#undef GEMM_PHASE
}

constexpr unsigned NAIVE_MASK = 0u;
extern "C" void kernel_launch(void* const* d_in, const int* in_sizes, int n_in, void* d_out, int out_size, void* d_ws, size_t ws_size, hipStream_t stream) {
    static int grid = 0;
    if (grid == 0) {
        if (n_in != 23 || in_sizes[0] != M * DM || out_size != M * DM || ws_size < WS_END) { fprintf(stderr, "kernel_launch: unexpected shapes (n_in %d, in0 %d, out %d, ws %zu)\n", n_in, n_in > 0 ? in_sizes[0] : -1, out_size, ws_size); grid = -1; return; }
        if (hipFuncSetAttribute((const void*)k_attn_naive, hipFuncAttributeMaxDynamicSharedMemorySize, ATN_LDS) != hipSuccess) { fprintf(stderr, "kernel_launch: hipFuncSetAttribute failed\n"); grid = -1; return; }
        if (hipFuncSetAttribute((const void*)mega, hipFuncAttributeMaxDynamicSharedMemorySize, LDS_BYTES) != hipSuccess) { fprintf(stderr, "kernel_launch: hipFuncSetAttribute(mega) failed\n"); grid = -1; return; }
        int dev = 0, cus = 0, per_cu = 0;
        if (hipGetDevice(&dev) != hipSuccess || hipDeviceGetAttribute(&cus, hipDeviceAttributeMultiprocessorCount, dev) != hipSuccess) { grid = -1; return; }
        if (hipOccupancyMaxActiveBlocksPerMultiprocessor(&per_cu, (const void*)mega, NWAVES * 64, LDS_BYTES) != hipSuccess || per_cu < 1) { fprintf(stderr, "kernel_launch: occupancy query says %d blocks per CU\n", per_cu); grid = -1; (void)hipGetLastError(); return; }
        grid = cus;
        if (grid != 256) fprintf(stderr, "kernel_launch: note: %d CUs\n", grid);
    }
    if (grid < 0) return;
    Args a{};
    for (int i = 0; i < 23; ++i) a.p.in[i] = (const float*)d_in[i];
    a.p.out = (float*)d_out; a.p.ws = (unsigned char*)d_ws;
    (void)hipMemsetAsync((unsigned char*)d_ws + WS_CTL, 0, CTL_ZERO_BYTES, stream);
    int li = 0;
    for (int ph = 0; ph < NPH;) {
        if (NAIVE_MASK & (1u << ph)) {
            if (ph == 2) k_attn_naive<<<4096, 256, ATN_LDS, stream>>>(a.p);
            else if (ph == 7) k_conv<<<2048, 256, 0, stream>>>(a.p);
            else if (ph == 9) k_scan_naive<<<BATCH * DM / 256, 256, 0, stream>>>(a.p);
            else if (ph == 13) k_final_norm<<<2048, 256, 0, stream>>>(a.p);
            ++ph; continue;
        }
        int e = ph; while (e < NPH && !(NAIVE_MASK & (1u << e))) ++e;
        a.ph_lo = ph; a.ph_hi = e; a.li = li++;
        hipLaunchKernelGGL(mega, dim3(grid), dim3(NWAVES * 64), LDS_BYTES, stream, a);
        ph = e;
    }
}
```

Baseline: 2.492 ms.

## Rewrite weight transpose without LDS and add phase-duplication timing scaffold

Weight conversion now has each lane load a 32-element column strip into registers and write packed bf16 directly, with no LDS staging. The fallback naive kernels and the multi-launch loop are removed, so a single persistent launch always runs. Attention output moves to a dedicated workspace slot and the scan output region is renamed. A DUP_PHASE compile macro can re-run one phase into a dummy buffer for profiling; it is disabled by default.

```diff
diff --git a/kernel.hip b/kernel.hip
--- a/kernel.hip
+++ b/kernel.hip
@@ -8,6 +8,9 @@
 typedef unsigned u32x4 __attribute__((ext_vector_type(4)));
 typedef unsigned u32x2 __attribute__((ext_vector_type(2)));
 
+#ifndef DUP_PHASE
+#define DUP_PHASE (-1)
+#endif
 constexpr int BATCH = 8, SEQ = 4096, DM = 1024, FF = 4096, M = BATCH * SEQ;
 constexpr int NH = 8;
 constexpr float NORM_EPS = 1e-6f, SUBLN_EPS = 1e-5f;
@@ -22,9 +25,10 @@
 constexpr size_t WS_WQKV = 4 * MiB, WS_WO = 10 * MiB, WS_W1 = 12 * MiB  , WS_W2 = 28 * MiB  , WS_WYX = 44 * MiB, WS_WG = 48 * MiB, WS_WRO = 49 * MiB;
 constexpr size_t WS_XB = 52 * MiB;
 constexpr size_t WS_R = 116 * MiB;
-constexpr size_t WS_Q = WS_R, WS_K = WS_R + 64 * MiB, WS_V = WS_R + 128 * MiB, WS_H = WS_R;
-constexpr size_t WS_Y = WS_R, WS_XC = WS_R + 64 * MiB, WS_XP = WS_R + 128 * MiB, WS_LAU = WS_R + 128 * MiB;
+constexpr size_t WS_Q = WS_R, WS_K = WS_R + 64 * MiB, WS_V = WS_R + 128 * MiB, WS_O = WS_R + 192 * MiB, WS_H = WS_R;
+constexpr size_t WS_Y = WS_R, WS_XC = WS_R + 64 * MiB, WS_XP = WS_R + 128 * MiB, WS_LAU = WS_R + 128 * MiB, WS_G = WS_XC;
 constexpr size_t WS_END = WS_R + 256 * MiB;
+constexpr size_t WS_DUMMY = WS_END;
 
 struct Params { const float* in[23]; float* out; unsigned char* ws; };
 
@@ -65,37 +69,38 @@
 }
 
 template <class RowMap>
-__device__ __forceinline__ void tr_item(const float* W, int N, int K, bf16_t* WT, const float* g, LAS float* scr, int item, int lane, RowMap rm) {
-    const int nblk = N / 32, kb = item / nblk, nb = item % nblk, k0 = 64 * kb, n0 = 32 * nb;
-#pragma unroll 8
-    for (int i = 0; i < 32; ++i) { const int kk = 2 * i + (lane >> 5); float v = W[(size_t)(k0 + kk) * N + n0 + (lane & 31)]; if (g) v *= g[k0 + kk]; scr[kk * 33 + (lane & 31)] = v; }
-    asm volatile("s_waitcnt lgkmcnt(0)" ::: "memory");
-    const int c = lane & 7;
-#pragma unroll
-    for (int j = 0; j < 4; ++j) { const int n = (lane >> 3) + 8 * j; const LAS float* s = scr + (8 * c) * 33 + n;
-        u32x4 o; o.x = pk2(s[0 * 33], s[1 * 33]); o.y = pk2(s[2 * 33], s[3 * 33]); o.z = pk2(s[4 * 33], s[5 * 33]); o.w = pk2(s[6 * 33], s[7 * 33]);
-        *(u32x4*)(WT + (size_t)rm(n0 + n) * K + k0 + 8 * c) = o; }
-    asm volatile("s_waitcnt lgkmcnt(0)" ::: "memory");
+__device__ __forceinline__ void tr_item(const float* W, int N, int K, bf16_t* WT, const float* g, int item, int lane, RowMap rm) {
+    const int nkb = K / 32, kb = item % nkb, nb = item / nkb, k0 = 32 * kb, n = 64 * nb + lane;
+    const float* src = W + (size_t)k0 * N + n;
+    float v[32];
+#pragma unroll
+    for (int i = 0; i < 32; ++i) v[i] = src[(size_t)i * N];
+    if (g) {
+#pragma unroll
+        for (int i = 0; i < 32; ++i) v[i] *= g[k0 + i]; }
+    bf16_t* dst = WT + (size_t)rm(n) * K + k0;
+#pragma unroll
+    for (int j = 0; j < 4; ++j) *(u32x4*)(dst + 8 * j) = pk8((f32x4){v[8 * j], v[8 * j + 1], v[8 * j + 2], v[8 * j + 3]}, (f32x4){v[8 * j + 4], v[8 * j + 5], v[8 * j + 6], v[8 * j + 7]});
 }
 struct MapId { int base; __device__ __forceinline__ int operator()(int n) const { return base + n; } };
 struct MapQKV { __device__ __forceinline__ int operator()(int n) const { return n < 2048 ? (n & ~63) + rope_phys(n & 63) : n; } };
 struct MapGate { int base; __device__ __forceinline__ int operator()(int d) const { return base + 8 * (d >> 2) + (d & 3); } };
 
-__device__ __forceinline__ void prologue_work(const Params& p, int gw, int nw, int lane, LAS float* scr) {
+__device__ __forceinline__ void prologue_work(const Params& p, int gw, int nw, int lane) {
     unsigned char* ws = p.ws;
-    constexpr int IT_QKV = 16 * 96, IT_SQ = 16 * 32, IT_W1 = 16 * 128, IT_W2 = 64 * 32, IT_G = 4 * 8;
+    constexpr int IT_QKV = 32 * 48, IT_SQ = 32 * 16, IT_W1 = 32 * 64, IT_W2 = 128 * 16, IT_G = 8 * 4;
     constexpr int NIT = IT_QKV + IT_SQ + 2 * IT_W1 + 2 * IT_W2 + 2 * IT_SQ + 8 * IT_G + IT_SQ;
     for (int it = gw; it < NIT; it += nw) {
         int r = it;
-        if (r < IT_QKV) { tr_item(p.in[I_WQKV], 3072, 1024, (bf16_t*)(ws + WS_WQKV), p.in[I_MIXG], scr, r, lane, MapQKV{}); continue; } r -= IT_QKV;
-        if (r < IT_SQ) { tr_item(p.in[I_WO], 1024, 1024, (bf16_t*)(ws + WS_WO), nullptr, scr, r, lane, MapId{0}); continue; } r -= IT_SQ;
-        if (r < 2 * IT_W1) { const int l = r / IT_W1; tr_item(p.in[I_W1] + (size_t)l * 1024 * 4096, 4096, 1024, (bf16_t*)(ws + WS_W1 + l * 8 * MiB), p.in[I_MLPG] + l * 1024, scr, r % IT_W1, lane, MapId{0}); continue; } r -= 2 * IT_W1;
-        if (r < 2 * IT_W2) { const int l = r / IT_W2; tr_item(p.in[I_W2] + (size_t)l * 1024 * 4096, 1024, 4096, (bf16_t*)(ws + WS_W2 + l * 8 * MiB), nullptr, scr, r % IT_W2, lane, MapId{0}); continue; } r -= 2 * IT_W2;
-        if (r < IT_SQ) { tr_item(p.in[I_RWY], 1024, 1024, (bf16_t*)(ws + WS_WYX), p.in[I_MIXG] + 1024, scr, r, lane, MapId{0}); continue; } r -= IT_SQ;
-        if (r < IT_SQ) { tr_item(p.in[I_RWX], 1024, 1024, (bf16_t*)(ws + WS_WYX), p.in[I_MIXG] + 1024, scr, r, lane, MapId{1024}); continue; } r -= IT_SQ;
+        if (r < IT_QKV) { tr_item(p.in[I_WQKV], 3072, 1024, (bf16_t*)(ws + WS_WQKV), p.in[I_MIXG], r, lane, MapQKV{}); continue; } r -= IT_QKV;
+        if (r < IT_SQ) { tr_item(p.in[I_WO], 1024, 1024, (bf16_t*)(ws + WS_WO), nullptr, r, lane, MapId{0}); continue; } r -= IT_SQ;
+        if (r < 2 * IT_W1) { const int l = r / IT_W1; tr_item(p.in[I_W1] + (size_t)l * 1024 * 4096, 4096, 1024, (bf16_t*)(ws + WS_W1 + l * 8 * MiB), p.in[I_MLPG] + l * 1024, r % IT_W1, lane, MapId{0}); continue; } r -= 2 * IT_W1;
+        if (r < 2 * IT_W2) { const int l = r / IT_W2; tr_item(p.in[I_W2] + (size_t)l * 1024 * 4096, 1024, 4096, (bf16_t*)(ws + WS_W2 + l * 8 * MiB), nullptr, r % IT_W2, lane, MapId{0}); continue; } r -= 2 * IT_W2;
+        if (r < IT_SQ) { tr_item(p.in[I_RWY], 1024, 1024, (bf16_t*)(ws + WS_WYX), p.in[I_MIXG] + 1024, r, lane, MapId{0}); continue; } r -= IT_SQ;
+        if (r < IT_SQ) { tr_item(p.in[I_RWX], 1024, 1024, (bf16_t*)(ws + WS_WYX), p.in[I_MIXG] + 1024, r, lane, MapId{1024}); continue; } r -= IT_SQ;
         if (r < 8 * IT_G) { const int w = r / IT_G, grp = w & 3, isi = w >> 2;
-            tr_item(p.in[isi ? I_RWI : I_RWA] + (size_t)grp * 65536, 256, 256, (bf16_t*)(ws + WS_WG), nullptr, scr, r % IT_G, lane, MapGate{grp * 512 + isi * 4}); continue; } r -= 8 * IT_G;
-        tr_item(p.in[I_RWO], 1024, 1024, (bf16_t*)(ws + WS_WRO), nullptr, scr, r, lane, MapId{0});
+            tr_item(p.in[isi ? I_RWI : I_RWA] + (size_t)grp * 65536, 256, 256, (bf16_t*)(ws + WS_WG), nullptr, r % IT_G, lane, MapGate{grp * 512 + isi * 4}); continue; } r -= 8 * IT_G;
+        tr_item(p.in[I_RWO], 1024, 1024, (bf16_t*)(ws + WS_WRO), nullptr, r, lane, MapId{0});
     }
     float* par = (float*)(ws + WS_PAR);
     float* cosT = (float*)(ws + WS_ROPE); float* sinT = cosT + 4096 * 32;
@@ -201,161 +206,7 @@
     static constexpr bool HAS_ROW_END = false;
 };
 
-__global__ void __launch_bounds__(256) k_prologue(Params p) {
-    __shared__ float scr[4][64 * 33];
-    const int lane = threadIdx.x & 63, wave = threadIdx.x >> 6;
-    prologue_work(p, blockIdx.x * 4 + wave, gridDim.x * 4, lane, (LAS float*)&scr[wave][0]);
-}
-
-template <class Epi>
-__global__ void __launch_bounds__(256) k_gemm_naive(const bf16_t* A, int lda, const bf16_t* Bt, int ldb, int K, int agrp, Epi epi) {
-    __shared__ float As[32][68]; __shared__ float Bs[32][132];
-    const int tid = threadIdx.x, tx = tid & 15, ty = tid >> 4;
-    const int n0 = blockIdx.x * 128, m0 = blockIdx.y * 64;
-    const int acol = agrp ? (n0 >> 9) * 256 : 0;
-    float acc[4][8];
-#pragma unroll
-    for (int i = 0; i < 4; ++i)
-#pragma unroll
-        for (int j = 0; j < 8; ++j) acc[i][j] = 0.f;
-    for (int k0 = 0; k0 < K; k0 += 32) {
-        { const int row = tid >> 2, kc = (tid & 3) * 8; float f[8]; unpk8(*(const u32x4*)(A + (size_t)(m0 + row) * lda + acol + k0 + kc), f);
-#pragma unroll
-          for (int e = 0; e < 8; ++e) As[kc + e][row] = f[e]; }
-#pragma unroll
-        for (int j = 0; j < 2; ++j) { const int idx = tid + 256 * j, row = idx >> 2, kc = (idx & 3) * 8; float f[8]; unpk8(*(const u32x4*)(Bt + (size_t)(n0 + row) * ldb + k0 + kc), f);
-#pragma unroll
-          for (int e = 0; e < 8; ++e) Bs[kc + e][row] = f[e]; }
-        __syncthreads();
-#pragma unroll 4
-        for (int k = 0; k < 32; ++k) {
-            const f32x4 a = *(const f32x4*)&As[k][ty * 4]; const f32x4 b0 = *(const f32x4*)&Bs[k][tx * 8], b1 = *(const f32x4*)&Bs[k][tx * 8 + 4];
-#pragma unroll
-            for (int i = 0; i < 4; ++i) {
-#pragma unroll
-                for (int j = 0; j < 4; ++j) { acc[i][j] += a[i] * b0[j]; acc[i][4 + j] += a[i] * b1[j]; } }
-        }
-        __syncthreads();
-    }
-#pragma unroll
-    for (int i = 0; i < 4; ++i) { const int r = m0 + ty * 4 + i; const typename Epi::Ctx c = epi.row(r);
-        const float s = epi.apply(c, r, n0 + tx * 8, (f32x4){acc[i][0], acc[i][1], acc[i][2], acc[i][3]}, (f32x4){acc[i][4], acc[i][5], acc[i][6], acc[i][7]});
-        if (Epi::HAS_ROW_END) epi.row_end(r, s); }
-}
-
 constexpr int ATN_LDS = (64 * 129 * 2 + 64 * 128 + 2 * 64 * 65 + 256) * 4;
-static_assert(ATN_LDS <= 135168, "simple attention scratch must stay below the LDS control words");
-__global__ void __launch_bounds__(256) k_attn_naive(Params p) {
-    extern __shared__ __attribute__((aligned(16))) float sm[];
-    float* Qs = sm; float* Ks = Qs + 64 * 129; float* Vs = Ks + 64 * 129; float* Ss = Vs + 64 * 128; float* scl = Ss + 2 * 64 * 65; float* linv = scl + 128;
-    const int tid = threadIdx.x;
-    const int wg = blockIdx.x; const int qc = 63 - (wg >> 6), bh = wg & 63, b = bh >> 3, h = bh & 7;
-    const bf16_t* Qg = (const bf16_t*)(p.ws + WS_Q); const bf16_t* Kg = (const bf16_t*)(p.ws + WS_K); const bf16_t* Vg = (const bf16_t*)(p.ws + WS_V);
-    bf16_t* Og = (bf16_t*)(p.ws + WS_Q);
-    const float lam = ((const float*)(p.ws + WS_PAR))[0];
-    const size_t rowq = (size_t)b * SEQ + qc * 64;
-#pragma unroll
-    for (int i = 0; i < 4; ++i) { const int idx = tid + 256 * i, row = idx >> 4, pc = idx & 15; float f[8]; unpk8(*(const u32x4*)(Qg + (rowq + row) * DM + h * 128 + pc * 8), f);
-#pragma unroll
-        for (int e = 0; e < 8; ++e) Qs[row * 129 + pc * 8 + e] = f[e]; }
-    const int r = tid >> 2, part = tid & 3;
-    float o1[32], o2[32];
-#pragma unroll
-    for (int j = 0; j < 32; ++j) { o1[j] = 0.f; o2[j] = 0.f; }
-    float mrun = -INFINITY, lrun = 0.f;
-    for (int jt = 0; jt <= qc; ++jt) {
-        const size_t rowk = (size_t)b * SEQ + jt * 64;
-        __syncthreads();
-#pragma unroll
-        for (int i = 0; i < 4; ++i) { const int idx = tid + 256 * i, row = idx >> 4, pc = idx & 15; float f[8];
-            unpk8(*(const u32x4*)(Kg + (rowk + row) * DM + h * 128 + pc * 8), f);
-#pragma unroll
-            for (int e = 0; e < 8; ++e) Ks[row * 129 + pc * 8 + e] = f[e];
-            unpk8(*(const u32x4*)(Vg + (rowk + row) * DM + h * 128 + pc * 8), f);
-#pragma unroll
-            for (int e = 0; e < 8; ++e) Vs[row * 128 + pc * 8 + e] = f[e]; }
-        __syncthreads();
-#pragma unroll
-        for (int c = 0; c < 2; ++c) {
-            float acc[16];
-#pragma unroll
-            for (int kk = 0; kk < 16; ++kk) acc[kk] = 0.f;
-            for (int d = 0; d < 64; ++d) { const float qv = Qs[r * 129 + c * 64 + d];
-#pragma unroll
-                for (int kk = 0; kk < 16; ++kk) acc[kk] += qv * Ks[(part * 16 + kk) * 129 + c * 64 + d]; }
-#pragma unroll
-            for (int kk = 0; kk < 16; ++kk) Ss[(c * 64 + r) * 65 + part * 16 + kk] = acc[kk];
-        }
-        __syncthreads();
-        if (tid < 128) { float* s = Ss + tid * 65; float mx = -INFINITY;
-            for (int k = 0; k < 64; ++k) mx = fmaxf(mx, s[k]);
-            const float mn = fmaxf(mrun, mx), sc = exp2f(mrun - mn); float sum = 0.f;
-            for (int k = 0; k < 64; ++k) { const float e = exp2f(s[k] - mn); s[k] = e; sum += e; }
-            lrun = lrun * sc + sum; mrun = mn; scl[tid] = sc; }
-        __syncthreads();
-        { const float s1 = scl[r], s2 = scl[64 + r];
-#pragma unroll
-          for (int j = 0; j < 32; ++j) { o1[j] *= s1; o2[j] *= s2; }
-          for (int k = 0; k < 64; ++k) { const float p1 = Ss[r * 65 + k], p2 = Ss[(64 + r) * 65 + k];
-#pragma unroll
-              for (int j4 = 0; j4 < 8; ++j4) { const f32x4 v = *(const f32x4*)&Vs[k * 128 + part * 32 + 4 * j4];
-#pragma unroll
-                  for (int e = 0; e < 4; ++e) { o1[4 * j4 + e] += p1 * v[e]; o2[4 * j4 + e] += p2 * v[e]; } } } }
-    }
-    __syncthreads();
-    if (tid < 128) linv[tid] = 1.0f / lrun;
-    __syncthreads();
-    { const float i1 = linv[r], i2 = linv[64 + r] * lam; float ss = 0.f;
-#pragma unroll
-      for (int j = 0; j < 32; ++j) { o1[j] = o1[j] * i1 - o2[j] * i2; ss += o1[j] * o1[j]; }
-      ss += __shfl_xor(ss, 1); ss += __shfl_xor(ss, 2);
-      const float rn = rsqrtf(ss * (1.0f / 128.0f) + SUBLN_EPS) * (1.0f - LAMBDA_INIT);
-      const float* g = p.in[I_SUBG] + part * 32;
-      bf16_t* orow = Og + (rowq + r) * DM + h * 128 + part * 32;
-#pragma unroll
-      for (int j8 = 0; j8 < 4; ++j8) { f32x4 a, bq;
-#pragma unroll
-          for (int e = 0; e < 4; ++e) { a[e] = o1[8 * j8 + e] * rn * g[8 * j8 + e]; bq[e] = o1[8 * j8 + 4 + e] * rn * g[8 * j8 + 4 + e]; }
-          *(u32x4*)(orow + 8 * j8) = pk8(a, bq); } }
-}
-
-__global__ void __launch_bounds__(256) k_conv(Params p) {
-    const bf16_t* XP = (const bf16_t*)(p.ws + WS_XP); bf16_t* XC = (bf16_t*)(p.ws + WS_XC);
-    const float* cw = p.in[I_CONVW]; const float* cb = p.in[I_CONVB];
-    for (size_t i = (size_t)blockIdx.x * 256 + threadIdx.x; i < (size_t)M * 128; i += (size_t)gridDim.x * 256) {
-        const int row = (int)(i >> 7), c = (int)(i & 127) * 8, t = row & (SEQ - 1);
-        float acc[8];
-#pragma unroll
-        for (int e = 0; e < 8; ++e) acc[e] = cb[c + e];
-#pragma unroll
-        for (int j = 0; j < 4; ++j) { const int tt = t - 3 + j; if (tt >= 0) { float f[8]; unpk8(*(const u32x4*)(XP + (size_t)(row - 3 + j) * DM + c), f);
-#pragma unroll
-            for (int e = 0; e < 8; ++e) acc[e] += cw[j * DM + c + e] * f[e]; } }
-        *(u32x4*)(XC + (size_t)row * DM + c) = pk8((f32x4){acc[0], acc[1], acc[2], acc[3]}, (f32x4){acc[4], acc[5], acc[6], acc[7]});
-    }
-}
-
-__global__ void __launch_bounds__(256) k_scan_naive(Params p) {
-    const unsigned* LAU = (const unsigned*)(p.ws + WS_LAU); bf16_t* Y = (bf16_t*)(p.ws + WS_Y);
-    const int id = blockIdx.x * 256 + threadIdx.x; const int b = id >> 10, c = id & 1023;
-    float h = 0.f;
-    const size_t base = (size_t)b * SEQ * DM + c;
-#pragma unroll 8
-    for (int t = 0; t < SEQ; ++t) { const unsigned w = LAU[base + (size_t)t * DM]; const float la = bf2f(w & 0xffffu), u = bf2f(w >> 16);
-        h = __expf(la) * h + u; const float y = bf2f(Y[base + (size_t)t * DM]); Y[base + (size_t)t * DM] = (bf16_t)f2bf(h * y); }
-}
-
-__global__ void __launch_bounds__(256) k_final_norm(Params p) {
-    const int lane = threadIdx.x & 63; const int gw = blockIdx.x * 4 + (threadIdx.x >> 6), nw = gridDim.x * 4;
-    const f32x4* g4 = (const f32x4*)p.in[I_FING] + lane;
-    for (int m = gw; m < M; m += nw) { f32x4* xr = (f32x4*)(p.out + (size_t)m * DM) + lane; f32x4 v[4]; float s = 0.f;
-#pragma unroll
-        for (int j = 0; j < 4; ++j) { v[j] = xr[64 * j]; s += (v[j].x * v[j].x + v[j].y * v[j].y) + (v[j].z * v[j].z + v[j].w * v[j].w); }
-        const float rs = rsqrtf(wave_sum(s) * (1.0f / DM) + NORM_EPS);
-#pragma unroll
-        for (int j = 0; j < 4; ++j) xr[64 * j] = v[j] * rs * g4[64 * j]; }
-}
-
 
 namespace pg8 {
 #define PG8_LAS __attribute__((address_space(3)))
@@ -800,7 +651,7 @@
     const float lam = ((const float*)(p.ws + WS_PAR))[0];
     const int bh = vcu >> 2, qq = vcu & 3;
     for (int i = 0; i < 8; ++i) { const int s = qq + 4 * (i >> 1); const int j = (i & 1) ? 31 - s : s;
-        attn_unit(bh >> 3, bh & 7, j, Q, K, V, (bf16_t*)(p.ws + WS_Q), p.in[I_SUBG], lam, lds); }
+        attn_unit(bh >> 3, bh & 7, j, Q, K, V, (bf16_t*)(p.ws + WS_O), p.in[I_SUBG], lam, lds); }
 }
 }
 
@@ -809,7 +660,7 @@
     const int tid = threadIdx.x;
     const int qc = 63 - (wg >> 6), bh = wg & 63, b = bh >> 3, h = bh & 7;
     const bf16_t* Qg = (const bf16_t*)(p.ws + WS_Q); const bf16_t* Kg = (const bf16_t*)(p.ws + WS_K); const bf16_t* Vg = (const bf16_t*)(p.ws + WS_V);
-    bf16_t* Og = (bf16_t*)(p.ws + WS_Q);
+    bf16_t* Og = (bf16_t*)(p.ws + WS_O);
     const float lam = ((const float*)(p.ws + WS_PAR))[0];
     const size_t rowq = (size_t)b * SEQ + qc * 64;
     __syncthreads();
@@ -877,46 +728,66 @@
           for (int e = 0; e < 4; ++e) { a[e] = o1[8 * j8 + e] * rn * g[8 * j8 + e]; bq[e] = o1[8 * j8 + 4 + e] * rn * g[8 * j8 + 4 + e]; }
           *(u32x4*)(orow + 8 * j8) = pk8(a, bq); } }
 }
-__device__ __forceinline__ void conv_phase(const Params& p, size_t gtid, size_t nthreads) {
+__device__ __forceinline__ void conv_phase(const Params& p, int gtid, int nthreads) {
     const bf16_t* XP = (const bf16_t*)(p.ws + WS_XP); bf16_t* XC = (bf16_t*)(p.ws + WS_XC);
     const float* cw = p.in[I_CONVW]; const float* cb = p.in[I_CONVB];
-    for (size_t i = gtid; i < (size_t)M * 128; i += nthreads) {
-        const int row = (int)(i >> 7), c = (int)(i & 127) * 8, t = row & (SEQ - 1);
-        float acc[8];
-#pragma unroll
-        for (int e = 0; e < 8; ++e) acc[e] = cb[c + e];
-#pragma unroll
-        for (int j = 0; j < 4; ++j) { const int tt = t - 3 + j; if (tt >= 0) { float f[8]; unpk8(*(const u32x4*)(XP + (size_t)(row - 3 + j) * DM + c), f);
-#pragma unroll
-            for (int e = 0; e < 8; ++e) acc[e] += cw[j * DM + c + e] * f[e]; } }
-        *(u32x4*)(XC + (size_t)row * DM + c) = pk8((f32x4){acc[0], acc[1], acc[2], acc[3]}, (f32x4){acc[4], acc[5], acc[6], acc[7]});
+    for (int it = gtid; it < (M / 16) * 128; it += nthreads) {
+        const int c = (it & 127) * 8, r0 = (it >> 7) * 16;
+        float w[4][8], bias[8];
+#pragma unroll
+        for (int j = 0; j < 4; ++j) { const f32x4 a = *(const f32x4*)(cw + j * DM + c), b = *(const f32x4*)(cw + j * DM + c + 4);
+#pragma unroll
+            for (int e = 0; e < 4; ++e) { w[j][e] = a[e]; w[j][4 + e] = b[e]; } }
+        { const f32x4 a = *(const f32x4*)(cb + c), b = *(const f32x4*)(cb + c + 4);
+#pragma unroll
+          for (int e = 0; e < 4; ++e) { bias[e] = a[e]; bias[4 + e] = b[e]; } }
+        float x0[8], x1[8], x2[8];
+        if ((r0 & (SEQ - 1)) != 0) { unpk8(*(const u32x4*)(XP + (size_t)(r0 - 3) * DM + c), x0); unpk8(*(const u32x4*)(XP + (size_t)(r0 - 2) * DM + c), x1); unpk8(*(const u32x4*)(XP + (size_t)(r0 - 1) * DM + c), x2); }
+        else {
+#pragma unroll
+            for (int e = 0; e < 8; ++e) { x0[e] = 0.f; x1[e] = 0.f; x2[e] = 0.f; } }
+#pragma unroll
+        for (int i = 0; i < 16; ++i) { float x3[8]; unpk8(*(const u32x4*)(XP + (size_t)(r0 + i) * DM + c), x3); float acc[8];
+#pragma unroll
+            for (int e = 0; e < 8; ++e) acc[e] = bias[e] + w[0][e] * x0[e] + w[1][e] * x1[e] + w[2][e] * x2[e] + w[3][e] * x3[e];
+            *(u32x4*)(XC + (size_t)(r0 + i) * DM + c) = pk8((f32x4){acc[0], acc[1], acc[2], acc[3]}, (f32x4){acc[4], acc[5], acc[6], acc[7]});
+#pragma unroll
+            for (int e = 0; e < 8; ++e) { x0[e] = x1[e]; x1[e] = x2[e]; x2[e] = x3[e]; } }
     }
 }
 __device__ __forceinline__ void scan_item(const Params& p, LAS float* sm, int item) {
-    const unsigned* LAU = (const unsigned*)(p.ws + WS_LAU); bf16_t* Y = (bf16_t*)(p.ws + WS_Y);
+    const unsigned* LAU = (const unsigned*)(p.ws + WS_LAU); const bf16_t* Y = (const bf16_t*)(p.ws + WS_Y); bf16_t* Gt = (bf16_t*)(p.ws + WS_G);
     const int tid = threadIdx.x, seg = tid >> 5, ch = tid & 31; const int b = item >> 5, cb = item & 31;
-    const size_t base = ((size_t)b * SEQ + (size_t)seg * 256) * DM + cb * 32 + ch;
-    float h = 0.f, A = 0.f;
-#pragma unroll 8
-    for (int t = 0; t < 256; ++t) { const unsigned w = LAU[base + (size_t)t * DM]; const float la = bf2f(w & 0xffffu), u = bf2f(w >> 16); h = __expf(la) * h + u; A += la; }
+    const size_t base0 = (size_t)b * SEQ * DM + cb * 32 + ch;
+    float carry = 0.f;
     __syncthreads();
-    sm[tid] = A; sm[512 + tid] = h;
-    __syncthreads();
-    float carry = 0.f;
-    for (int s2 = 0; s2 < seg; ++s2) carry = __expf(sm[s2 * 32 + ch]) * carry + sm[512 + s2 * 32 + ch];
-    h = carry;
-#pragma unroll 8
-    for (int t = 0; t < 256; ++t) { const unsigned w = LAU[base + (size_t)t * DM]; const float la = bf2f(w & 0xffffu), u = bf2f(w >> 16); h = __expf(la) * h + u;
-        const float y = bf2f(Y[base + (size_t)t * DM]); Y[base + (size_t)t * DM] = (bf16_t)f2bf(h * y); }
-}
-__device__ __forceinline__ void final_norm_phase(const Params& p, int gw, int nw, int lane) {
+    for (int chunk = 0; chunk < 16; ++chunk) {
+        const size_t base = base0 + (size_t)(chunk * 256 + seg * 16) * DM;
+        unsigned w[16]; bf16_t yv[16];
+#pragma unroll
+        for (int i = 0; i < 16; ++i) { w[i] = LAU[base + (size_t)i * DM]; yv[i] = Y[base + (size_t)i * DM]; }
+        float av[16], h = 0.f, As = 0.f;
+#pragma unroll
+        for (int i = 0; i < 16; ++i) { const float la = bf2f(w[i] & 0xffffu); av[i] = __expf(la); As += la; h = av[i] * h + bf2f(w[i] >> 16); }
+        LAS float* ex = sm + (chunk & 1) * 1024;
+        ex[tid] = As; ex[512 + tid] = h;
+        __syncthreads();
+        float cur = carry, cin = 0.f;
+#pragma unroll
+        for (int s2 = 0; s2 < 16; ++s2) { if (s2 == seg) cin = cur; cur = __expf(ex[s2 * 32 + ch]) * cur + ex[512 + s2 * 32 + ch]; }
+        carry = cur; h = cin;
+#pragma unroll
+        for (int i = 0; i < 16; ++i) { h = av[i] * h + bf2f(w[i] >> 16); Gt[base + (size_t)i * DM] = (bf16_t)f2bf(h * bf2f(yv[i])); }
+    }
+}
+__device__ __forceinline__ void final_norm_phase(const Params& p, float* dst, int gw, int nw, int lane) {
     const f32x4* g4 = (const f32x4*)p.in[I_FING] + lane;
-    for (int m = gw; m < M; m += nw) { f32x4* xr = (f32x4*)(p.out + (size_t)m * DM) + lane; f32x4 v[4]; float s = 0.f;
+    for (int m = gw; m < M; m += nw) { const f32x4* xr = (const f32x4*)(p.out + (size_t)m * DM) + lane; f32x4* orow = (f32x4*)(dst + (size_t)m * DM) + lane; f32x4 v[4]; float s = 0.f;
 #pragma unroll
         for (int j = 0; j < 4; ++j) { v[j] = xr[64 * j]; s += (v[j].x * v[j].x + v[j].y * v[j].y) + (v[j].z * v[j].z + v[j].w * v[j].w); }
         const float rs = rsqrtf(wave_sum(s) * (1.0f / DM) + NORM_EPS);
 #pragma unroll
-        for (int j = 0; j < 4; ++j) xr[64 * j] = v[j] * rs * g4[64 * j]; }
+        for (int j = 0; j < 4; ++j) orow[64 * j] = v[j] * rs * g4[64 * j]; }
 }
 
 struct Args { Params p; int ph_lo, ph_hi, li, pad; };
@@ -938,35 +809,45 @@
     bf16_t* XB = (bf16_t*)(ws + WS_XB);
 #define GEMM_PHASE(ET, EOBJ, AP, LDA, BP, LDB, NN, KK, AGRP) do { pg8::Gemm g{(const bf16_t*)(AP), (const bf16_t*)(BP), M, NN, KK, LDA, LDB, AGRP}; pg8::StaticOrder S; S.init(M, NN, G, bx); \
         pg8::EpiAdapt<ET> E{EOBJ}; pg8::gemm_phase<pg8::EpiAdapt<ET>, pg8::StaticOrder, true, true>(lds, g, S, E); } while (0)
-    if (IN(0)) { prologue_work(a.p, vcu * NWAVES + wave, G * NWAVES, lane, (LAS float*)(lds + wave * 16384)); SEAM(0); }
-    if (IN(1)) { GEMM_PHASE(EpiQKV, (EpiQKV{ssq, cosT, sinT, (bf16_t*)(ws + WS_Q)}), XB, DM, ws + WS_WQKV, DM, 3072, DM, 0); SEAM(1); }
+#ifndef DUP_PHASE
+#define DUP_PHASE (-1)
+#endif
+#define REPS(k) for (int rep_ = (DUP_PHASE == (k)) ? 0 : 1; rep_ < 2; ++rep_)
+#define FIRST_OF_DUP (rep_ == 0)
+    float* dummy_f32 = (float*)(ws + WS_DUMMY);
+    if (IN(0)) { REPS(0) prologue_work(a.p, vcu * NWAVES + wave, G * NWAVES, lane); SEAM(0); }
+    if (IN(1)) { REPS(1) GEMM_PHASE(EpiQKV, (EpiQKV{ssq, cosT, sinT, (bf16_t*)(ws + WS_Q)}), XB, DM, ws + WS_WQKV, DM, 3072, DM, 0); SEAM(1); }
 #if defined(SIMPLE_ATTN)
     if (IN(2)) { for (int wg = bx; wg < 4096; wg += G) attn_simple_unit(a.p, (LAS float*)lds, wg); __syncthreads(); SEAM(2); }
 #else
-    if (IN(2)) { attn::attn_phase(a.p, lds, vcu); SEAM(2); }
+    if (IN(2)) { REPS(2) attn::attn_phase(a.p, lds, vcu); SEAM(2); }
 #endif
-    if (IN(3)) { GEMM_PHASE(EpiRes, (EpiRes{a.p.in[I_X], a.p.out, XB, ssq + M}), ws + WS_Q, DM, ws + WS_WO, DM, DM, DM, 0); SEAM(3); }
-    if (IN(4)) { GEMM_PHASE(EpiUp, (EpiUp{ssq + M, (bf16_t*)(ws + WS_H)}), XB, DM, ws + WS_W1, DM, FF, DM, 0); SEAM(4); }
-    if (IN(5)) { GEMM_PHASE(EpiRes, (EpiRes{a.p.out, a.p.out, XB, ssq + 2 * M}), ws + WS_H, FF, ws + WS_W2, FF, DM, FF, 0); SEAM(5); }
-    if (IN(6)) { GEMM_PHASE(EpiRecIn, (EpiRecIn{ssq + 2 * M, (bf16_t*)(ws + WS_Y), (bf16_t*)(ws + WS_XP)}), XB, DM, ws + WS_WYX, DM, 2048, DM, 0); SEAM(6); }
-    if (IN(7)) { conv_phase(a.p, (size_t)vcu * (NWAVES * 64) + tid, (size_t)G * (NWAVES * 64)); SEAM(7); }
-    if (IN(8)) { GEMM_PHASE(EpiGates, (EpiGates{a.p.in[I_RBA], a.p.in[I_RBI], par + 256, (const bf16_t*)(ws + WS_XC), (bf16_t*)(ws + WS_LAU)}), ws + WS_XC, DM, ws + WS_WG, 256, 2048, 256, 1); SEAM(8); }
-    if (IN(9)) { for (int it = bx; it < BATCH * 32; it += G) scan_item(a.p, (LAS float*)lds, it); __syncthreads(); SEAM(9); }
-    if (IN(10)) { GEMM_PHASE(EpiRes, (EpiRes{a.p.out, a.p.out, XB, ssq + 3 * M}), ws + WS_Y, DM, ws + WS_WRO, DM, DM, DM, 0); SEAM(10); }
-    if (IN(11)) { GEMM_PHASE(EpiUp, (EpiUp{ssq + 3 * M, (bf16_t*)(ws + WS_H)}), XB, DM, ws + WS_W1 + 8 * MiB, DM, FF, DM, 0); SEAM(11); }
-    if (IN(12)) { GEMM_PHASE(EpiRes, (EpiRes{a.p.out, a.p.out, nullptr, nullptr}), ws + WS_H, FF, ws + WS_W2 + 8 * MiB, FF, DM, FF, 0); SEAM(12); }
-    if (IN(13)) { final_norm_phase(a.p, vcu * NWAVES + wave, G * NWAVES, lane); }
+    if (IN(3)) { REPS(3) { if (FIRST_OF_DUP) GEMM_PHASE(EpiRes, (EpiRes{a.p.in[I_X], dummy_f32, nullptr, nullptr}), ws + WS_O, DM, ws + WS_WO, DM, DM, DM, 0);
+                           else GEMM_PHASE(EpiRes, (EpiRes{a.p.in[I_X], a.p.out, XB, ssq + M}), ws + WS_O, DM, ws + WS_WO, DM, DM, DM, 0); } SEAM(3); }
+    if (IN(4)) { REPS(4) GEMM_PHASE(EpiUp, (EpiUp{ssq + M, (bf16_t*)(ws + WS_H)}), XB, DM, ws + WS_W1, DM, FF, DM, 0); SEAM(4); }
+    if (IN(5)) { REPS(5) { if (FIRST_OF_DUP) GEMM_PHASE(EpiRes, (EpiRes{a.p.out, dummy_f32, nullptr, nullptr}), ws + WS_H, FF, ws + WS_W2, FF, DM, FF, 0);
+                           else GEMM_PHASE(EpiRes, (EpiRes{a.p.out, a.p.out, XB, ssq + 2 * M}), ws + WS_H, FF, ws + WS_W2, FF, DM, FF, 0); } SEAM(5); }
+    if (IN(6)) { REPS(6) GEMM_PHASE(EpiRecIn, (EpiRecIn{ssq + 2 * M, (bf16_t*)(ws + WS_Y), (bf16_t*)(ws + WS_XP)}), XB, DM, ws + WS_WYX, DM, 2048, DM, 0); SEAM(6); }
+    if (IN(7)) { REPS(7) conv_phase(a.p, vcu * (NWAVES * 64) + tid, G * (NWAVES * 64)); SEAM(7); }
+    if (IN(8)) { REPS(8) GEMM_PHASE(EpiGates, (EpiGates{a.p.in[I_RBA], a.p.in[I_RBI], par + 256, (const bf16_t*)(ws + WS_XC), (bf16_t*)(ws + WS_LAU)}), ws + WS_XC, DM, ws + WS_WG, 256, 2048, 256, 1); SEAM(8); }
+    if (IN(9)) { REPS(9) { for (int it = bx; it < BATCH * 32; it += G) scan_item(a.p, (LAS float*)lds, it); __syncthreads(); } SEAM(9); }
+    if (IN(10)) { REPS(10) { if (FIRST_OF_DUP) GEMM_PHASE(EpiRes, (EpiRes{a.p.out, dummy_f32, nullptr, nullptr}), ws + WS_G, DM, ws + WS_WRO, DM, DM, DM, 0);
+                             else GEMM_PHASE(EpiRes, (EpiRes{a.p.out, a.p.out, XB, ssq + 3 * M}), ws + WS_G, DM, ws + WS_WRO, DM, DM, DM, 0); } SEAM(10); }
+    if (IN(11)) { REPS(11) GEMM_PHASE(EpiUp, (EpiUp{ssq + 3 * M, (bf16_t*)(ws + WS_H)}), XB, DM, ws + WS_W1 + 8 * MiB, DM, FF, DM, 0); SEAM(11); }
+    if (IN(12)) { REPS(12) { if (FIRST_OF_DUP) GEMM_PHASE(EpiRes, (EpiRes{a.p.out, dummy_f32, nullptr, nullptr}), ws + WS_H, FF, ws + WS_W2 + 8 * MiB, FF, DM, FF, 0);
+                             else GEMM_PHASE(EpiRes, (EpiRes{a.p.out, a.p.out, nullptr, nullptr}), ws + WS_H, FF, ws + WS_W2 + 8 * MiB, FF, DM, FF, 0); } SEAM(12); }
+    if (IN(13)) { REPS(13) final_norm_phase(a.p, FIRST_OF_DUP ? dummy_f32 : a.p.out, vcu * NWAVES + wave, G * NWAVES, lane); }
 #undef IN
 #undef SEAM
 #undef GEMM_PHASE
-}
-
-constexpr unsigned NAIVE_MASK = 0u;
+#undef REPS
+#undef FIRST_OF_DUP
+}
+
 extern "C" void kernel_launch(void* const* d_in, const int* in_sizes, int n_in, void* d_out, int out_size, void* d_ws, size_t ws_size, hipStream_t stream) {
     static int grid = 0;
     if (grid == 0) {
-        if (n_in != 23 || in_sizes[0] != M * DM || out_size != M * DM || ws_size < WS_END) { fprintf(stderr, "kernel_launch: unexpected shapes (n_in %d, in0 %d, out %d, ws %zu)\n", n_in, n_in > 0 ? in_sizes[0] : -1, out_size, ws_size); grid = -1; return; }
-        if (hipFuncSetAttribute((const void*)k_attn_naive, hipFuncAttributeMaxDynamicSharedMemorySize, ATN_LDS) != hipSuccess) { fprintf(stderr, "kernel_launch: hipFuncSetAttribute failed\n"); grid = -1; return; }
+        if (n_in != 23 || in_sizes[0] != M * DM || out_size != M * DM || ws_size < WS_END + (DUP_PHASE >= 0 ? 128 * MiB : 0)) { fprintf(stderr, "kernel_launch: unexpected shapes (n_in %d, in0 %d, out %d, ws %zu)\n", n_in, n_in > 0 ? in_sizes[0] : -1, out_size, ws_size); grid = -1; return; }
         if (hipFuncSetAttribute((const void*)mega, hipFuncAttributeMaxDynamicSharedMemorySize, LDS_BYTES) != hipSuccess) { fprintf(stderr, "kernel_launch: hipFuncSetAttribute(mega) failed\n"); grid = -1; return; }
         int dev = 0, cus = 0, per_cu = 0;
         if (hipGetDevice(&dev) != hipSuccess || hipDeviceGetAttribute(&cus, hipDeviceAttributeMultiprocessorCount, dev) != hipSuccess) { grid = -1; return; }
@@ -979,18 +860,6 @@
     for (int i = 0; i < 23; ++i) a.p.in[i] = (const float*)d_in[i];
     a.p.out = (float*)d_out; a.p.ws = (unsigned char*)d_ws;
     (void)hipMemsetAsync((unsigned char*)d_ws + WS_CTL, 0, CTL_ZERO_BYTES, stream);
-    int li = 0;
-    for (int ph = 0; ph < NPH;) {
-        if (NAIVE_MASK & (1u << ph)) {
-            if (ph == 2) k_attn_naive<<<4096, 256, ATN_LDS, stream>>>(a.p);
-            else if (ph == 7) k_conv<<<2048, 256, 0, stream>>>(a.p);
-            else if (ph == 9) k_scan_naive<<<BATCH * DM / 256, 256, 0, stream>>>(a.p);
-            else if (ph == 13) k_final_norm<<<2048, 256, 0, stream>>>(a.p);
-            ++ph; continue;
-        }
-        int e = ph; while (e < NPH && !(NAIVE_MASK & (1u << e))) ++e;
-        a.ph_lo = ph; a.ph_hi = e; a.li = li++;
-        hipLaunchKernelGGL(mega, dim3(grid), dim3(NWAVES * 64), LDS_BYTES, stream, a);
-        ph = e;
-    }
-}
+    a.ph_lo = 0; a.ph_hi = NPH; a.li = 0;
+    hipLaunchKernelGGL(mega, dim3(grid), dim3(NWAVES * 64), LDS_BYTES, stream, a);
+}
```

Result: faster. 2.415 ms (-3.1%).
